# Optimization experiments

Hardware: AMD Instinct MI355X
Metric: run time of the kernel (lower is better)

The kernel has to match this reference:

```python
"""Two consecutive layers of a hybrid autoregressive decoder trunk.

Each layer: pre-RMSNorm -> one combined input projection whose columns are
partitioned into an HGRN2 head group (gated linear recurrence with state
expansion, chunkwise form) and an NSA head group (compressed / selected /
sliding-window attention with gates, QK-norm, rotary) -> concatenation over
head groups -> one output projection -> residual; then pre-RMSNorm -> SwiGLU
FFN -> residual.

Input  x: (BATCH, SEQ, D_MODEL) float32
Output  : (BATCH, SEQ, D_MODEL)
"""
import jax, jax.numpy as jnp
from jax import lax
import numpy as np

D_MODEL = 1024
BATCH = 32
SEQ = 2048
DEPTH = 2

HG_HEADS = 4
HG_DIM = 128
HG_WIDTH = HG_HEADS * HG_DIM
HG_CHUNK = 64
NSA_HEADS = 8
NSA_KV_HEADS = 2
NSA_GROUP = NSA_HEADS // NSA_KV_HEADS
NSA_DIM = 64
NSA_WIDTH = NSA_HEADS * NSA_DIM
NSA_KV_WIDTH = NSA_KV_HEADS * NSA_DIM
CMP_LEN = 32
CMP_STRIDE = 16
CMP_HIDDEN = 256
SLC_LEN = 64
SLC_TOP = 16
SLC_QBLOCK = 32
WINDOW = 512
SWA_QBLOCK = 128
N_BRANCH = 3
MIX_WIDTH = HG_WIDTH + NSA_WIDTH
D_FF = ((8 * D_MODEL + 3 * 256 - 1) // (3 * 256)) * 256
ROPE_THETA = 10000.0
RMS_EPS = 1e-6
NEG = -1e30
FORCED_SCORE = 1e9
IN_SPLITS = (HG_WIDTH, HG_WIDTH, HG_WIDTH, HG_WIDTH, NSA_WIDTH,
             NSA_KV_WIDTH, NSA_KV_WIDTH, NSA_KV_WIDTH, NSA_KV_WIDTH, NSA_KV_WIDTH, NSA_KV_WIDTH,
             NSA_HEADS * N_BRANCH)
IN_WIDTH = sum(IN_SPLITS)
IN_SPLIT_POINTS = tuple(int(v) for v in np.cumsum(IN_SPLITS)[:-1])


def rms_norm(x, gain):
    xf = x.astype(jnp.float32)
    y = xf * lax.rsqrt(jnp.mean(xf * xf, axis=-1, keepdims=True) + RMS_EPS)
    return (y * gain.astype(jnp.float32)).astype(x.dtype)


def rope(x, pos):
    half = x.shape[-1] // 2
    freqs = ROPE_THETA ** (-jnp.arange(half, dtype=jnp.float32) / half)
    ang = pos.astype(jnp.float32)[:, None] * freqs[None, :]
    cos = jnp.cos(ang)[:, None, :]
    sin = jnp.sin(ang)[:, None, :]
    xf = x.astype(jnp.float32)
    x1, x2 = xf[..., :half], xf[..., half:]
    return jnp.concatenate([x1 * cos - x2 * sin, x1 * sin + x2 * cos], axis=-1).astype(x.dtype)


def hgrn2_mixer(q, f_logit, i, g, lower_bound, g_norm):
    B, T, _ = q.shape
    dt = q.dtype
    n_chunk = T // HG_CHUNK
    lb = lower_bound.astype(jnp.float32)
    f = lb + (1.0 - lb) * jax.nn.sigmoid(f_logit.astype(jnp.float32))
    log_f = jnp.log(f)
    k = 1.0 - f
    qf = jax.nn.silu(q.astype(jnp.float32))
    v = i.astype(jnp.float32)

    def to_chunks(a):
        return a.reshape(B, n_chunk, HG_CHUNK, HG_HEADS, HG_DIM).transpose(1, 0, 3, 2, 4)

    causal = jnp.tril(jnp.ones((HG_CHUNK, HG_CHUNK), dtype=bool))[:, :, None]

    def step(S, xs):
        qc, kc, vc, lfc = xs
        b = jnp.cumsum(lfc, axis=2)
        diff = b[:, :, :, None, :] - b[:, :, None, :, :]
        decay = jnp.exp(jnp.where(causal, diff, -jnp.inf))
        A = jnp.einsum('bhtd,bhsd,bhtsd->bhts', qc, kc, decay)
        o = (jnp.einsum('bhts,bhsv->bhtv', A, vc)
             + jnp.einsum('bhtd,bhdv->bhtv', qc * jnp.exp(b), S))
        b_last = b[:, :, -1:, :]
        S = (jnp.exp(b_last[:, :, 0, :])[..., None] * S
             + jnp.einsum('bhsd,bhsv->bhdv', kc * jnp.exp(b_last - b), vc))
        return S, o

    S0 = jnp.zeros((B, HG_HEADS, HG_DIM, HG_DIM), jnp.float32)
    _, o = lax.scan(step, S0, (to_chunks(qf), to_chunks(k), to_chunks(v), to_chunks(log_f)))
    o = o.transpose(1, 0, 3, 2, 4).reshape(B, T, HG_HEADS, HG_DIM)
    o = rms_norm(o, g_norm) * jax.nn.silu(g.astype(jnp.float32).reshape(B, T, HG_HEADS, HG_DIM))
    return o.reshape(B, T, HG_WIDTH).astype(dt)


def compress(a, pe, w1, w2):
    B, T, G, d = a.shape
    R = CMP_LEN // CMP_STRIDE
    n_cmp = (T - CMP_LEN) // CMP_STRIDE + 1
    seg = a.reshape(B, T // CMP_STRIDE, CMP_STRIDE, G, d)
    blocks = jnp.concatenate([seg[:, r:r + n_cmp] for r in range(R)], axis=2)
    blocks = blocks + pe[None, None, :, None, :]
    flat = blocks.transpose(0, 1, 3, 2, 4).reshape(B, n_cmp, G, CMP_LEN * d)
    return jax.nn.silu(flat @ w1) @ w2


def cmp_to_slc_matrix(T):
    n_cmp = (T - CMP_LEN) // CMP_STRIDE + 1
    n_slc = T // SLC_LEN
    c_start = np.arange(n_cmp) * CMP_STRIDE
    c_end = c_start + CMP_LEN - 1
    s_start = np.arange(n_slc) * SLC_LEN
    s_end = s_start + SLC_LEN - 1
    M = (c_start[:, None] <= s_end[None, :]) & (c_end[:, None] >= s_start[None, :])
    return jnp.asarray(M.astype(np.float32))


def nsa_mixer(q, k_cmp, v_cmp, k_slc, v_slc, k_swa, v_swa, gate_logit, q_gain, k_gain,
              pe_k, w1_k, w2_k, pe_v, w1_v, w2_v):
    B, T, _ = q.shape
    dt = q.dtype
    H, G, Hg, d = NSA_HEADS, NSA_KV_HEADS, NSA_GROUP, NSA_DIM
    pos = jnp.arange(T)
    scale = d ** -0.5
    qr = rope(rms_norm(q.reshape(B, T, H, d), q_gain), pos)
    qg = qr.reshape(B, T, G, Hg, d)

    def kv_heads(a):
        return a.reshape(B, T, G, d)

    kc = compress(kv_heads(k_cmp), pe_k, w1_k, w2_k)
    vc = compress(kv_heads(v_cmp), pe_v, w1_v, w2_v)
    n_cmp = kc.shape[1]
    cmp_end = jnp.arange(n_cmp) * CMP_STRIDE + CMP_LEN - 1
    kc = rope(rms_norm(kc, k_gain[0]), cmp_end)
    s = jnp.einsum('btghd,bngd->bghtn', qg, kc).astype(jnp.float32) * scale
    m_cmp = cmp_end[None, :] <= pos[:, None]
    p_cmp = jax.nn.softmax(jnp.where(m_cmp, s, NEG), axis=-1) * m_cmp
    o_cmp = jnp.einsum('bghtn,bngd->btghd', p_cmp.astype(dt), vc)

    n_slc = T // SLC_LEN
    imp = jnp.einsum('bghtn,nj->bgtj', p_cmp, cmp_to_slc_matrix(T))
    blk = jnp.arange(n_slc)
    cur = pos // SLC_LEN
    forced = (blk[None, :] == 0) | (blk[None, :] == cur[:, None]) | (blk[None, :] == cur[:, None] - 1)
    causal_blk = blk[None, :] <= cur[:, None]
    score = jnp.where(forced, FORCED_SCORE, jnp.where(causal_blk, imp, NEG))
    top = min(SLC_TOP, n_slc)
    _, idx = lax.top_k(score, top)

    ks = rope(rms_norm(kv_heads(k_slc), k_gain[1]), pos)
    kb = ks.reshape(B, n_slc, SLC_LEN, G, d).transpose(0, 3, 1, 2, 4)
    vb = kv_heads(v_slc).reshape(B, n_slc, SLC_LEN, G, d).transpose(0, 3, 1, 2, 4)
    nq = T // SLC_QBLOCK
    q_blocks = qg.reshape(B, nq, SLC_QBLOCK, G, Hg, d).transpose(1, 0, 3, 4, 2, 5)
    idx_blocks = idx.reshape(B, G, nq, SLC_QBLOCK, top).transpose(2, 0, 1, 3, 4)
    t_blocks = pos.reshape(nq, SLC_QBLOCK)
    bi = jnp.arange(B)[:, None, None, None]
    gi = jnp.arange(G)[None, :, None, None]
    tok = jnp.arange(SLC_LEN)

    def slc_block(xs):
        qb, ib, tb = xs
        kg = kb[bi, gi, ib]
        vg = vb[bi, gi, ib]
        sb = jnp.einsum('bghqd,bgqnsd->bghqns', qb, kg).astype(jnp.float32) * scale
        kpos = ib[..., None] * SLC_LEN + tok
        mb = (kpos <= tb[None, None, :, None, None])[:, :, None]
        sb = jnp.where(mb, sb, NEG)
        pb = jax.nn.softmax(sb.reshape(B, G, Hg, SLC_QBLOCK, -1), axis=-1).reshape(sb.shape)
        return jnp.einsum('bghqns,bgqnsd->bghqd', pb.astype(dt), vg)

    o_slc = lax.map(slc_block, (q_blocks, idx_blocks, t_blocks))
    o_slc = o_slc.transpose(1, 0, 4, 2, 3, 5).reshape(B, T, G, Hg, d)

    kw = rope(rms_norm(kv_heads(k_swa), k_gain[2]), pos)
    vw = kv_heads(v_swa)
    kpad = jnp.pad(kw, ((0, 0), (WINDOW, 0), (0, 0), (0, 0)))
    vpad = jnp.pad(vw, ((0, 0), (WINDOW, 0), (0, 0), (0, 0)))
    nw = T // SWA_QBLOCK
    span = WINDOW + SWA_QBLOCK
    qw_blocks = qg.reshape(B, nw, SWA_QBLOCK, G, Hg, d).transpose(1, 0, 3, 4, 2, 5)

    def swa_block(xs):
        qb, n = xs
        start = n * SWA_QBLOCK
        kblk = lax.dynamic_slice_in_dim(kpad, start, span, axis=1)
        vblk = lax.dynamic_slice_in_dim(vpad, start, span, axis=1)
        tq = start + jnp.arange(SWA_QBLOCK)
        tk = start - WINDOW + jnp.arange(span)
        mw = (tk[None, :] <= tq[:, None]) & (tk[None, :] > tq[:, None] - WINDOW) & (tk[None, :] >= 0)
        sw = jnp.einsum('bghqd,bkgd->bghqk', qb, kblk).astype(jnp.float32) * scale
        pw = jax.nn.softmax(jnp.where(mw, sw, NEG), axis=-1)
        return jnp.einsum('bghqk,bkgd->bghqd', pw.astype(dt), vblk)

    o_swa = lax.map(swa_block, (qw_blocks, jnp.arange(nw)))
    o_swa = o_swa.transpose(1, 0, 4, 2, 3, 5).reshape(B, T, G, Hg, d)

    gate = jax.nn.sigmoid(gate_logit.astype(jnp.float32)).reshape(B, T, G, Hg, N_BRANCH)
    o = (gate[..., 0:1] * o_cmp.astype(jnp.float32)
         + gate[..., 1:2] * o_slc.astype(jnp.float32)
         + gate[..., 2:3] * o_swa.astype(jnp.float32))
    return o.reshape(B, T, NSA_WIDTH).astype(dt)


def setup_inputs(seed: int = 0) -> dict:
    key = jax.random.key(seed)
    ks = jax.random.split(key, 20)

    def dense(k, shape, fan_in):
        return jax.random.normal(k, shape, jnp.float32) * fan_in ** -0.5

    def gain(k, shape):
        return 1.0 + 0.05 * jax.random.normal(k, shape, jnp.float32)

    return {
        'x': jax.random.normal(ks[0], (BATCH, SEQ, D_MODEL), jnp.float32),
        'w_in': dense(ks[1], (DEPTH, D_MODEL, IN_WIDTH), D_MODEL),
        'w_out': dense(ks[2], (DEPTH, MIX_WIDTH, D_MODEL), MIX_WIDTH),
        'hg_lb_logits': 0.1 * jax.random.normal(ks[3], (DEPTH, HG_WIDTH), jnp.float32),
        'hg_gnorm': gain(ks[4], (DEPTH, HG_DIM)),
        'q_gain': gain(ks[5], (DEPTH, NSA_DIM)),
        'k_gain': gain(ks[6], (DEPTH, N_BRANCH, NSA_DIM)),
        'cmp_pe_k': 0.1 * jax.random.normal(ks[7], (DEPTH, CMP_LEN, NSA_DIM), jnp.float32),
        'cmp_w1_k': dense(ks[8], (DEPTH, CMP_LEN * NSA_DIM, CMP_HIDDEN), CMP_LEN * NSA_DIM),
        'cmp_w2_k': dense(ks[9], (DEPTH, CMP_HIDDEN, NSA_DIM), CMP_HIDDEN),
        'cmp_pe_v': 0.1 * jax.random.normal(ks[10], (DEPTH, CMP_LEN, NSA_DIM), jnp.float32),
        'cmp_w1_v': dense(ks[11], (DEPTH, CMP_LEN * NSA_DIM, CMP_HIDDEN), CMP_LEN * NSA_DIM),
        'cmp_w2_v': dense(ks[12], (DEPTH, CMP_HIDDEN, NSA_DIM), CMP_HIDDEN),
        'w_ffn_in': dense(ks[13], (DEPTH, D_MODEL, 2 * D_FF), D_MODEL),
        'w_ffn_out': dense(ks[14], (DEPTH, D_FF, D_MODEL), D_FF),
        'norm_mix': gain(ks[15], (DEPTH, D_MODEL)),
        'norm_ffn': gain(ks[16], (DEPTH, D_MODEL)),
    }


def reference(x, w_in, w_out, hg_lb_logits, hg_gnorm, q_gain, k_gain,
              cmp_pe_k, cmp_w1_k, cmp_w2_k, cmp_pe_v, cmp_w1_v, cmp_w2_v,
              w_ffn_in, w_ffn_out, norm_mix, norm_ffn):
    lb = jnp.cumsum(jax.nn.softmax(hg_lb_logits.astype(jnp.float32), axis=0), axis=0)
    lb = lb - lb[0:1]
    h = x
    for l in range(DEPTH):
        xn = rms_norm(h, norm_mix[l])
        proj = xn @ w_in[l]
        (hq, hf, hi, hg, nq, kc, vc, ksl, vsl, ksw, vsw, ngate) = jnp.split(proj, IN_SPLIT_POINTS, axis=-1)
        o_hg = hgrn2_mixer(hq, hf, hi, hg, lb[l], hg_gnorm[l])
        o_nsa = nsa_mixer(nq, kc, vc, ksl, vsl, ksw, vsw, ngate, q_gain[l], k_gain[l],
                          cmp_pe_k[l], cmp_w1_k[l], cmp_w2_k[l], cmp_pe_v[l], cmp_w1_v[l], cmp_w2_v[l])
        mix = jnp.concatenate([o_hg, o_nsa], axis=-1)
        h = h + mix @ w_out[l]
        xn = rms_norm(h, norm_ffn[l])
        gu = xn @ w_ffn_in[l]
        g_ff, u_ff = gu[..., :D_FF], gu[..., D_FF:]
        h = h + (jax.nn.silu(g_ff) * u_ff) @ w_ffn_out[l]
    return h
```

## Files before the change

### kernel.hip

```cpp
#include <hip/hip_runtime.h>
#include <hip/hip_cooperative_groups.h>
#include <cstdio>
#include <cstdint>
namespace cg = cooperative_groups;
namespace pg8 {
#define PG8_LAS __attribute__((address_space(3)))
typedef unsigned short bf16_t;
typedef short bf16x8 __attribute__((ext_vector_type(8)));
typedef float f32x4 __attribute__((ext_vector_type(4)));
typedef unsigned u32x4 __attribute__((ext_vector_type(4)));
constexpr int BM = 256, BK = 64, HALF = 128, HTB = HALF * BK * 2  , STAGE_BYTES = 8 * HTB, NXCD = 8, WGM = 8;

__host__ __device__ __forceinline__ int lds_byte(int r, int c) { const int st = (r >> 4) * 2 + (c >> 5), rr = r & 15, cc = c & 31, ob = rr * 64 + cc * 2; return st * 1024 + (ob ^ (((ob >> 9) & 1) << 5)); }
__host__ __device__ __forceinline__ void stage_rc(int b, int& R, int& C) { const int st = b / 1024, sb = b % 1024, swz = sb ^ (((sb >> 9) & 1) << 5); R = (st >> 1) * 16 + swz / 64; C = (st & 1) * 32 + (swz % 64) / 2; }
__host__ __device__ __forceinline__ int perm32(int rho) { const int n = rho >> 4, i = rho & 15; return 8 * (i >> 2) + 4 * n + (i & 3); }

struct Unit { int pm, pn; };
struct Gemm { const bf16_t* A; const bf16_t* Bt; int M, N, K; };

struct StaticOrder {
    int nM, nN, nwg, G, c;
    __host__ __device__ void init(int M, int N, int G_, int c_) { nM = M / BM; nN = N / BM; nwg = nM * nN; G = G_; c = c_; }
    __host__ __device__ bool next(int i, Unit& u) const {
        const long L = (long)i * G + c; if (L >= nwg) return false;
        int wgid = (int)L; { const int q = nwg / NXCD, r = nwg % NXCD, xcd = wgid % NXCD, off = wgid / NXCD; wgid = (xcd < r ? xcd * (q + 1) : r * (q + 1) + (xcd - r) * q) + off; }
        const int nig = WGM * nN, gid = wgid / nig, fm = gid * WGM, gsz = (nM - fm) < WGM ? (nM - fm) : WGM;
        u.pm = fm + ((wgid % nig) % gsz); u.pn = (wgid % nig) / gsz; return true;
    }
    __device__ __forceinline__ void a_ready(const Unit&) const {}
    __device__ __forceinline__ void done(const Unit&) const {}
};

__device__ __forceinline__ unsigned cvt_pk_bf16(float lo, float hi) { unsigned r; asm volatile("v_cvt_pk_bf16_f32 %0, %1, %2" : "=v"(r) : "v"(lo), "v"(hi)); return r; }
typedef float f32x2 __attribute__((ext_vector_type(2)));
template <class Epi, class Sched, bool ALIGN_EPI = false, bool SP2 = false>
__device__ __forceinline__ void gemm_phase(PG8_LAS unsigned char* lds, const Gemm g, const Sched& S, const Epi& E, const int tid) {
    const int wid = __builtin_amdgcn_readfirstlane(tid >> 6), lane = tid & 63, wr = wid >> 2, wc = wid & 3, fr = lane & 15, fq = lane >> 4;
    const int K = g.K, nt = K / BK;
    unsigned voffA[2], voffB[2];
#pragma unroll
    for (int i = 0; i < 2; ++i) { int R, C; stage_rc(tid * 16 + i * 8192, R, C); const int Rb = Epi::PERM ? ((R & ~31) + perm32(R & 31)) : R;
        voffA[i] = (unsigned)(R * K + C) * 2u; voffB[i] = (unsigned)(Rb * K + C) * 2u; }
    const size_t kstep = (size_t)(BK * 2);
    const size_t hstep = (size_t)HALF * K * 2;
    const size_t tstep = 2 * hstep;
    const unsigned ldsw = (unsigned)wid * 1024u;
    const int aoff = lds_byte(wr * 64 + fr, fq * 8), boff = lds_byte(wc * 32 + fr, fq * 8);
#define PG8_SA(b, h) (((b) * 2 + (h)) * HTB)
#define PG8_SB(b, h) ((4 + (b) * 2 + (h)) * HTB)
#define PG8_STAGE(bufoff, gbase, voff) do { _Pragma("unroll") for (int _i = 0; _i < 2; ++_i) \
        __builtin_amdgcn_global_load_lds((const unsigned*)((const char*)(gbase) + (voff)[_i]), (PG8_LAS unsigned*)(lds + (bufoff) + ldsw + _i * 8192), 16, 0, 0); } while (0)
#define PG8_LDA(dst, b, h) do { _Pragma("unroll") for (int m = 0; m < 4; ++m) _Pragma("unroll") for (int k = 0; k < 2; ++k) dst[m][k] = *(const PG8_LAS bf16x8*)(lds + PG8_SA(b, h) + aoff + m * 2048 + k * 1024); } while (0)
#define PG8_LDB(dst, b, h) do { _Pragma("unroll") for (int n = 0; n < 2; ++n) _Pragma("unroll") for (int k = 0; k < 2; ++k) dst[n][k] = *(const PG8_LAS bf16x8*)(lds + PG8_SB(b, h) + boff + n * 2048 + k * 1024); } while (0)
#define PG8_MMA(ai, bj, At, Bt) do { __builtin_amdgcn_s_setprio(1); _Pragma("unroll") for (int m = 0; m < 4; ++m) _Pragma("unroll") for (int n = 0; n < 2; ++n) _Pragma("unroll") for (int k = 0; k < 2; ++k) \
        acc[ai][bj][m][n] = __builtin_amdgcn_mfma_f32_16x16x32_bf16(Bt[n][k], At[m][k], acc[ai][bj][m][n], 0, 0, 0); __builtin_amdgcn_s_setprio(0); } while (0)
#define PG8_WAIT_V(n) asm volatile("s_waitcnt vmcnt(" #n ")" ::: "memory")
#define PG8_WAIT_L(n) asm volatile("s_waitcnt lgkmcnt(" #n ")" ::: "memory")
#define PG8_BAR __builtin_amdgcn_s_barrier()
#define PG8_SCHED __builtin_amdgcn_sched_barrier(0)
    Unit cur, nxt; int ui = 0;
    if (!S.next(0, cur)) return;
    f32x4 acc[2][2][4][2];
#pragma unroll
    for (int a = 0; a < 2; ++a)
#pragma unroll
        for (int b = 0; b < 2; ++b)
#pragma unroll
            for (int m = 0; m < 4; ++m)
#pragma unroll
                for (int n = 0; n < 2; ++n) acc[a][b][m][n] = (f32x4){0.f, 0.f, 0.f, 0.f};
    bf16x8 At[4][2], B0[2][2], B1[2][2];
    const char* cA = (const char*)g.A + (size_t)cur.pm * tstep; const char* cB = (const char*)g.Bt + (size_t)cur.pn * tstep;
    S.a_ready(cur);
    if constexpr (SP2) {
        PG8_STAGE(PG8_SB(0, 0), cB, voffB); PG8_STAGE(PG8_SB(0, 1), cB + hstep, voffB); PG8_STAGE(PG8_SA(0, 0), cA, voffA); PG8_STAGE(PG8_SA(0, 1), cA + hstep, voffA);
        if (wr == 1) PG8_BAR;
        PG8_WAIT_V(2); PG8_BAR;
        PG8_STAGE(PG8_SB(1, 0), cB + kstep, voffB); PG8_STAGE(PG8_SA(1, 0), cA + kstep, voffA); PG8_STAGE(PG8_SB(1, 1), cB + hstep + kstep, voffB);
        PG8_WAIT_V(6); PG8_BAR;
    } else {
        PG8_STAGE(PG8_SB(0, 0), cB, voffB); PG8_STAGE(PG8_SA(0, 0), cA, voffA); PG8_STAGE(PG8_SB(0, 1), cB + hstep, voffB); PG8_STAGE(PG8_SA(0, 1), cA + hstep, voffA);
        if (wr == 1) PG8_BAR;
        PG8_WAIT_V(4); PG8_BAR;
        PG8_STAGE(PG8_SB(1, 0), cB + kstep, voffB); PG8_STAGE(PG8_SA(1, 0), cA + kstep, voffA); PG8_STAGE(PG8_SB(1, 1), cB + hstep + kstep, voffB);
        PG8_WAIT_V(6); PG8_BAR;
    }
    for (;;) {
        const bool has_next = S.next(ui + 1, nxt);
        const char* nA = has_next ? (const char*)g.A + (size_t)nxt.pm * tstep : cA; const char* nB = has_next ? (const char*)g.Bt + (size_t)nxt.pn * tstep : cB;
        for (int t = 0; t < nt; t += 2) {
            const bool last = (t == nt - 2);
            const char* a1 = cA + (size_t)(t + 1) * kstep;
            const char* a2 = last ? nA : cA + (size_t)(t + 2) * kstep; const char* b2 = last ? nB : cB + (size_t)(t + 2) * kstep;
            const char* a3 = a2 + kstep; const char* b3 = b2 + kstep;
            if (last && has_next) S.a_ready(nxt);
            if constexpr (SP2) {
            PG8_LDB(B0, 0, 0); PG8_LDB(B1, 0, 1); PG8_SCHED; PG8_LDA(At, 0, 0); PG8_STAGE(PG8_SA(1, 1), a1 + hstep, voffA);
            PG8_WAIT_V(8); PG8_WAIT_L(0); PG8_BAR; PG8_MMA(0, 0, At, B0); PG8_MMA(0, 1, At, B1); PG8_BAR; PG8_SCHED;
            PG8_LDA(At, 0, 1); PG8_STAGE(PG8_SB(0, 0), b2, voffB); PG8_STAGE(PG8_SB(0, 1), b2 + hstep, voffB); PG8_STAGE(PG8_SA(0, 0), a2, voffA);
            PG8_WAIT_V(8); PG8_WAIT_L(0); PG8_BAR; PG8_MMA(1, 0, At, B0); PG8_MMA(1, 1, At, B1); PG8_BAR; PG8_SCHED;
            PG8_LDB(B0, 1, 0); PG8_LDB(B1, 1, 1); PG8_SCHED; PG8_LDA(At, 1, 0); PG8_STAGE(PG8_SA(0, 1), a2 + hstep, voffA);
            PG8_WAIT_V(8); PG8_WAIT_L(0); PG8_BAR; PG8_MMA(0, 0, At, B0); PG8_MMA(0, 1, At, B1); PG8_BAR; PG8_SCHED;
            PG8_LDA(At, 1, 1); PG8_STAGE(PG8_SB(1, 0), b3, voffB); PG8_STAGE(PG8_SB(1, 1), b3 + hstep, voffB); PG8_STAGE(PG8_SA(1, 0), a3, voffA);
            PG8_WAIT_V(8); PG8_WAIT_L(0); PG8_BAR; PG8_MMA(1, 0, At, B0); PG8_MMA(1, 1, At, B1); PG8_BAR; PG8_SCHED;
            } else {
            PG8_LDB(B0, 0, 0); PG8_SCHED; PG8_LDA(At, 0, 0); PG8_STAGE(PG8_SA(1, 1), a1 + hstep, voffA);
            PG8_WAIT_L(8); PG8_BAR; PG8_WAIT_L(0); PG8_MMA(0, 0, At, B0); PG8_BAR; PG8_SCHED;
            PG8_LDB(B1, 0, 1); PG8_STAGE(PG8_SB(0, 0), b2, voffB);
            PG8_BAR; PG8_WAIT_L(0); PG8_MMA(0, 1, At, B1); PG8_BAR;
            PG8_LDA(At, 0, 1); PG8_STAGE(PG8_SA(0, 0), a2, voffA);
            PG8_BAR; PG8_WAIT_L(0); PG8_MMA(1, 0, At, B0); PG8_BAR; PG8_SCHED;
            PG8_STAGE(PG8_SB(0, 1), b2 + hstep, voffB);
            PG8_WAIT_V(6); PG8_BAR; PG8_MMA(1, 1, At, B1); PG8_BAR;
            PG8_LDB(B0, 1, 0); PG8_SCHED; PG8_LDA(At, 1, 0); PG8_STAGE(PG8_SA(0, 1), a2 + hstep, voffA);
            PG8_WAIT_L(8); PG8_BAR; PG8_WAIT_L(0); PG8_MMA(0, 0, At, B0); PG8_BAR; PG8_SCHED;
            PG8_LDB(B1, 1, 1); PG8_STAGE(PG8_SB(1, 0), b3, voffB);
            PG8_BAR; PG8_WAIT_L(0); PG8_MMA(0, 1, At, B1); PG8_BAR;
            PG8_LDA(At, 1, 1); PG8_STAGE(PG8_SA(1, 0), a3, voffA);
            PG8_BAR; PG8_WAIT_L(0); PG8_MMA(1, 0, At, B0); PG8_BAR; PG8_SCHED;
            PG8_STAGE(PG8_SB(1, 1), b3 + hstep, voffB);
            PG8_WAIT_V(6); PG8_BAR; PG8_MMA(1, 1, At, B1); PG8_BAR;
            }
        }
        if constexpr (ALIGN_EPI) { if (wr == 0) PG8_BAR; }
        if constexpr (!Epi::AFTER_DRAIN) { E(acc, cur, wr, wc, fr, fq); S.done(cur); }
        if (!has_next) break;
#pragma unroll
        for (int a = 0; a < 2; ++a)
#pragma unroll
            for (int b = 0; b < 2; ++b)
#pragma unroll
                for (int m = 0; m < 4; ++m)
#pragma unroll
                    for (int n = 0; n < 2; ++n) acc[a][b][m][n] = (f32x4){0.f, 0.f, 0.f, 0.f};
        cur = nxt; cA = nA; cB = nB; ++ui;
        if constexpr (ALIGN_EPI) { if (wr == 1) PG8_BAR; }
    }
    PG8_WAIT_V(0);
    if constexpr (!ALIGN_EPI) { if (wr == 0) PG8_BAR; }
    PG8_BAR;
    if constexpr (Epi::AFTER_DRAIN) { E.fused(acc, cur, wr, wc, fr, fq, lds, wid, lane); S.done(cur); }
#undef PG8_SA
#undef PG8_SB
#undef PG8_STAGE
#undef PG8_LDA
#undef PG8_LDB
#undef PG8_MMA
#undef PG8_WAIT_V
#undef PG8_WAIT_L
#undef PG8_BAR
#undef PG8_SCHED
}
}

#ifndef NSA_ZERO
#define NSA_ZERO 0
#endif

#define LAS __attribute__((address_space(3)))
typedef unsigned short bf16_t;
typedef short bf16x8 __attribute__((ext_vector_type(8)));
typedef short bf16x4 __attribute__((ext_vector_type(4)));
typedef float f32x4 __attribute__((ext_vector_type(4)));
typedef unsigned u32x4 __attribute__((ext_vector_type(4)));
typedef unsigned u32x2 __attribute__((ext_vector_type(2)));

constexpr int BATCH = 32, T = 2048, M = BATCH * T, DM = 1024, DEPTH = 2;
constexpr int NPROJ = 3584, INW = 3352, DFF = 2816;
constexpr int C_HQ = 0, C_HF = 512, C_HI = 1024, C_HG = 1536, C_NQ = 2048, C_KC = 2560, C_VC = 2688, C_KS = 2816, C_VS = 2944, C_KW = 3072, C_VW = 3200, C_GT = 3328;
constexpr float RMS_EPS = 1e-6f;
constexpr size_t MiB = 1u << 20;
constexpr size_t WS_CTL = 0, WS_WIN = 1 * MiB, WS_WOUT = 15 * MiB, WS_WFFI = 19 * MiB, WS_WFFO = 41 * MiB, WS_W1T = 52 * MiB, WS_W2T = 56 * MiB;
constexpr size_t WS_XN = 64 * MiB, WS_MIX = 192 * MiB, WS_LOGF = 320 * MiB, WS_PROJ = 448 * MiB, WS_QN = 896 * MiB;
constexpr size_t WS_KS = WS_XN, WS_KW = WS_XN + 16 * MiB, WS_VST = WS_XN + 32 * MiB, WS_VWT = WS_XN + 48 * MiB, WS_KC = WS_XN + 64 * MiB, WS_VCT = WS_XN + 65 * MiB, WS_END = 960 * MiB;
constexpr int LDS_BYTES = 143360;
constexpr int NTHREADS = 512;

struct Params { const float* in[17]; float* out; unsigned char* ws; int ph_lo, ph_hi; };

__device__ __forceinline__ float bf2f(bf16_t v) { return __uint_as_float(((unsigned)v) << 16); }
__device__ __forceinline__ unsigned pk2(float lo, float hi) { return pg8::cvt_pk_bf16(lo, hi); }
__device__ __forceinline__ bf16_t f2bf(float f) { return (bf16_t)(pk2(f, 0.f) & 0xffffu); }
__device__ __forceinline__ float wave_sum(float v) {
#pragma unroll
    for (int o = 1; o < 64; o <<= 1) v += __shfl_xor(v, o);
    return v;
}
__device__ __forceinline__ float fast_sigmoid(float x) { return __builtin_amdgcn_rcpf(1.f + __expf(-x)); }
__device__ __forceinline__ float fast_silu(float x) { return x * fast_sigmoid(x); }
#define LDS_WAIT() asm volatile("s_waitcnt lgkmcnt(0)" ::: "memory")
#define MFMA16(a, b, c) __builtin_amdgcn_mfma_f32_16x16x32_bf16((a), (b), (c), 0, 0, 0)

struct EpiProj {
    static constexpr bool PERM = true, AFTER_DRAIN = false;
    bf16_t* P; float* LOGF; const float* lb;
    __device__ __forceinline__ void operator()(const f32x4 (&acc)[2][2][4][2], const pg8::Unit& u, int wr, int wc, int fr, int fq) const {
        const int row0 = u.pm * 256 + wr * 64 + fr;
        const int col0 = u.pn * 256 + wc * 32 + 8 * fq;
        if (u.pn == 2 || u.pn == 3) {
#pragma unroll
            for (int bj = 0; bj < 2; ++bj) {
                const int cc = col0 + bj * 128 - C_HF;
                const f32x4 l0 = *(const f32x4*)(lb + cc), l1 = *(const f32x4*)(lb + cc + 4);
#pragma unroll
                for (int ai = 0; ai < 2; ++ai)
#pragma unroll
                    for (int m = 0; m < 4; ++m) {
                        const f32x4 z0 = acc[ai][bj][m][0], z1 = acc[ai][bj][m][1];
                        f32x4 o0, o1;
#pragma unroll
                        for (int e = 0; e < 4; ++e) {
                            const float s0 = 1.f / (1.f + expf(-z0[e])), s1 = 1.f / (1.f + expf(-z1[e]));
                            o0[e] = logf(l0[e] + (1.f - l0[e]) * s0); o1[e] = logf(l1[e] + (1.f - l1[e]) * s1);
                        }
                        float* dst = LOGF + (size_t)(row0 + ai * 128 + m * 16) * 512 + cc;
                        *(f32x4*)dst = o0; *(f32x4*)(dst + 4) = o1;
                    }
            }
        } else {
#pragma unroll
            for (int ai = 0; ai < 2; ++ai)
#pragma unroll
                for (int m = 0; m < 4; ++m) {
                    bf16_t* rowp = P + (size_t)(row0 + ai * 128 + m * 16) * NPROJ + col0;
#pragma unroll
                    for (int bj = 0; bj < 2; ++bj) {
                        const f32x4 v0 = acc[ai][bj][m][0], v1 = acc[ai][bj][m][1];
                        u32x4 w; w.x = pk2(v0[0], v0[1]); w.y = pk2(v0[2], v0[3]); w.z = pk2(v1[0], v1[1]); w.w = pk2(v1[2], v1[3]);
                        *(u32x4*)(rowp + bj * 128) = w;
                    }
                }
        }
    }
};
struct EpiRes {
    static constexpr bool PERM = true, AFTER_DRAIN = false;
    const float* base; float* out;
    __device__ __forceinline__ void operator()(const f32x4 (&acc)[2][2][4][2], const pg8::Unit& u, int wr, int wc, int fr, int fq) const {
        const int row0 = u.pm * 256 + wr * 64 + fr;
        const int col0 = u.pn * 256 + wc * 32 + 8 * fq;
#pragma unroll
        for (int ai = 0; ai < 2; ++ai)
#pragma unroll
            for (int m = 0; m < 4; ++m) {
                const size_t off = (size_t)(row0 + ai * 128 + m * 16) * DM + col0;
#pragma unroll
                for (int bj = 0; bj < 2; ++bj) {
                    const f32x4 b0 = *(const f32x4*)(base + off + bj * 128), b1 = *(const f32x4*)(base + off + bj * 128 + 4);
                    *(f32x4*)(out + off + bj * 128) = b0 + acc[ai][bj][m][0];
                    *(f32x4*)(out + off + bj * 128 + 4) = b1 + acc[ai][bj][m][1];
                }
            }
    }
};
struct EpiSwiGLU {
    static constexpr bool PERM = true, AFTER_DRAIN = false;
    bf16_t* A;
    __device__ __forceinline__ void operator()(const f32x4 (&acc)[2][2][4][2], const pg8::Unit& u, int wr, int wc, int fr, int fq) const {
        const int row0 = u.pm * 256 + wr * 64 + fr;
        const int col0 = u.pn * 128 + wc * 32 + 8 * fq;
#pragma unroll
        for (int ai = 0; ai < 2; ++ai)
#pragma unroll
            for (int m = 0; m < 4; ++m) {
                const f32x4 g0 = acc[ai][0][m][0], g1 = acc[ai][0][m][1], u0 = acc[ai][1][m][0], u1 = acc[ai][1][m][1];
                float r[8];
#pragma unroll
                for (int e = 0; e < 4; ++e) { r[e] = fast_silu(g0[e]) * u0[e]; r[4 + e] = fast_silu(g1[e]) * u1[e]; }
                u32x4 w; w.x = pk2(r[0], r[1]); w.y = pk2(r[2], r[3]); w.z = pk2(r[4], r[5]); w.w = pk2(r[6], r[7]);
                *(u32x4*)(A + (size_t)(row0 + ai * 128 + m * 16) * DFF + col0) = w;
            }
    }
};

__device__ __forceinline__ void transpose_item(const float* __restrict__ W, int K, int N, int nblk, bf16_t* WT, int mode, LAS float* scr, int item, int lane) {
    const int kb = item / nblk, nb = item % nblk, k0 = 64 * kb, n0 = 32 * nb;
    const int n = n0 + (lane & 31);
#pragma unroll 8
    for (int i = 0; i < 32; ++i) { const int kk = 2 * i + (lane >> 5); scr[kk * 33 + (lane & 31)] = (n < N) ? W[(size_t)(k0 + kk) * N + n] : 0.f; }
    LDS_WAIT();
    const int c = lane & 7;
#pragma unroll
    for (int j = 0; j < 4; ++j) {
        const int nl = (lane >> 3) + 8 * j, nn = n0 + nl;
        int row = nn;
        if (mode == 1) row = (nn < DFF) ? ((nn >> 7) * 256 + (nn & 127)) : ((((nn - DFF) >> 7) * 256) + 128 + ((nn - DFF) & 127));
        const LAS float* s = scr + (8 * c) * 33 + nl;
        u32x4 o; o.x = pk2(s[0 * 33], s[1 * 33]); o.y = pk2(s[2 * 33], s[3 * 33]); o.z = pk2(s[4 * 33], s[5 * 33]); o.w = pk2(s[6 * 33], s[7 * 33]);
        *(u32x4*)(WT + (size_t)row * K + k0 + 8 * c) = o;
    }
    LDS_WAIT();
}
__device__ __forceinline__ void rms_row_to_bf16(const float* xrow, const float* gain, bf16_t* orow, int lane) {
    const f32x4* xr = (const f32x4*)xrow + lane;
    const f32x4* gr = (const f32x4*)gain + lane;
    f32x4 v[4]; float s = 0.f;
#pragma unroll
    for (int j = 0; j < 4; ++j) { v[j] = xr[64 * j]; s += (v[j].x * v[j].x + v[j].y * v[j].y) + (v[j].z * v[j].z + v[j].w * v[j].w); }
    const float rstd = 1.f / sqrtf(wave_sum(s) * (1.f / DM) + RMS_EPS);
    unsigned long long* o8 = (unsigned long long*)orow + lane;
#pragma unroll
    for (int j = 0; j < 4; ++j) { const f32x4 g = gr[64 * j];
        o8[64 * j] = (unsigned long long)pk2(v[j].x * rstd * g.x, v[j].y * rstd * g.y) | ((unsigned long long)pk2(v[j].z * rstd * g.z, v[j].w * rstd * g.w) << 32); }
}
__device__ __forceinline__ void norm_phase(const float* src, const float* gain, bf16_t* XN, int gw, int NGW, int lane) {
    for (int m = gw; m < M; m += NGW) rms_row_to_bf16(src + (size_t)m * DM, gain, XN + (size_t)m * DM, lane);
}
__device__ __forceinline__ void prologue_phase(const Params& p, LAS unsigned char* lds, int gw, int NGW, int wave, int lane) {
    LAS float* scr = (LAS float*)(lds + wave * 16384);
    unsigned char* ws = p.ws;
    constexpr int I_IN = 16 * 112, I_OUT = 16 * 32, I_FFI = 16 * 176, I_FFO = 44 * 32, I_W1 = 32 * 8, I_W2 = 4 * 2;
    constexpr int PER_LAYER = I_IN + I_OUT + I_FFI + I_FFO + 2 * I_W1 + 2 * I_W2;
    for (int it = gw; it < DEPTH * PER_LAYER; it += NGW) {
        const int l = it / PER_LAYER; int r = it % PER_LAYER;
        if (r < I_IN) { transpose_item(p.in[1] + (size_t)l * DM * INW, DM, INW, 112, (bf16_t*)(ws + WS_WIN) + (size_t)l * NPROJ * DM, 0, scr, r, lane); continue; } r -= I_IN;
        if (r < I_OUT) { transpose_item(p.in[2] + (size_t)l * DM * DM, DM, DM, 32, (bf16_t*)(ws + WS_WOUT) + (size_t)l * DM * DM, 0, scr, r, lane); continue; } r -= I_OUT;
        if (r < I_FFI) { transpose_item(p.in[13] + (size_t)l * DM * 2 * DFF, DM, 2 * DFF, 176, (bf16_t*)(ws + WS_WFFI) + (size_t)l * 2 * DFF * DM, 1, scr, r, lane); continue; } r -= I_FFI;
        if (r < I_FFO) { transpose_item(p.in[14] + (size_t)l * DFF * DM, DFF, DM, 32, (bf16_t*)(ws + WS_WFFO) + (size_t)l * DM * DFF, 0, scr, r, lane); continue; } r -= I_FFO;
        if (r < I_W1) { transpose_item(p.in[8] + (size_t)l * 2048 * 256, 2048, 256, 8, (bf16_t*)(ws + WS_W1T) + (size_t)(l * 2 + 0) * 256 * 2048, 0, scr, r, lane); continue; } r -= I_W1;
        if (r < I_W1) { transpose_item(p.in[11] + (size_t)l * 2048 * 256, 2048, 256, 8, (bf16_t*)(ws + WS_W1T) + (size_t)(l * 2 + 1) * 256 * 2048, 0, scr, r, lane); continue; } r -= I_W1;
        if (r < I_W2) { transpose_item(p.in[9] + (size_t)l * 256 * 64, 256, 64, 2, (bf16_t*)(ws + WS_W2T) + (size_t)(l * 2 + 0) * 64 * 256, 0, scr, r, lane); continue; } r -= I_W2;
        transpose_item(p.in[12] + (size_t)l * 256 * 64, 256, 64, 2, (bf16_t*)(ws + WS_W2T) + (size_t)(l * 2 + 1) * 64 * 256, 0, scr, r, lane);
    }
    if (gw == 0) {
        unsigned* ctl = (unsigned*)(ws + WS_CTL);
        if (lane < 2) ctl[64 * lane] = 0u;
        float* LB = (float*)(ws + WS_CTL + 4096);
        for (int c = lane; c < 512; c += 64) { const float l0 = p.in[3][c], l1 = p.in[3][512 + c]; LB[c] = 0.f; LB[512 + c] = 1.f / (1.f + expf(l0 - l1)); }
    }
    norm_phase(p.in[0], p.in[15], (bf16_t*)(ws + WS_XN), gw, NGW, lane);
}

constexpr float ROPE_C = 0.41524101186092034f;
constexpr float QSCALE = 0.125f * 1.4426950408889634f;
__device__ __forceinline__ void prep_item(const Params& p, int l, int item, LAS unsigned char* lds, int tid, int wave, int lane) {
    const int b = item >> 5, tc = item & 31, m0 = b * T + tc * 64;
    unsigned char* ws = p.ws;
    const bf16_t* PROJ = (const bf16_t*)(ws + WS_PROJ);
    LAS bf16_t* Vt = (LAS bf16_t*)lds;
#pragma unroll
    for (int k = 0; k < 4; ++k) {
        const int c = tid + 512 * k, token = c >> 5, part = c & 31;
        const int col = part < 16 ? C_VS + part * 8 : C_VW + (part - 16) * 8;
        const u32x4 v = *(const u32x4*)(PROJ + (size_t)(m0 + token) * NPROJ + col);
        *(LAS u32x4*)(Vt + token * 264 + part * 8) = v;
    }
    {
        const int i = lane & 31, hf = lane >> 5;
        const float freq = exp2f(-(float)i * ROPE_C);
        const float* qg = p.in[5] + l * 64; const float* kg = p.in[6] + l * 192;
        const float gq1 = qg[i], gq2 = qg[i + 32], gs1 = kg[64 + i], gs2 = kg[96 + i], gw1 = kg[128 + i], gw2 = kg[160 + i];
        bf16_t* QN = (bf16_t*)(ws + WS_QN); bf16_t* KS = (bf16_t*)(ws + WS_KS); bf16_t* KW = (bf16_t*)(ws + WS_KW);
        for (int tl = 0; tl < 8; ++tl) {
            const int token = 8 * wave + tl, t = tc * 64 + token;
            float sn, cs; sincosf((float)t * freq, &sn, &cs);
            const bf16_t* row = PROJ + (size_t)(m0 + token) * NPROJ;
#pragma unroll
            for (int k = 0; k < 6; ++k) {
                const int hd = 2 * k + hf;
                const int col = hd < 8 ? C_NQ + hd * 64 : (hd < 10 ? C_KS + (hd - 8) * 64 : C_KW + (hd - 10) * 64);
                const float x1 = bf2f(row[col + i]), x2 = bf2f(row[col + 32 + i]);
                float ss = x1 * x1 + x2 * x2;
                ss += __shfl_xor(ss, 1); ss += __shfl_xor(ss, 2); ss += __shfl_xor(ss, 4); ss += __shfl_xor(ss, 8); ss += __shfl_xor(ss, 16);
                const float rstd = 1.f / sqrtf(ss * (1.f / 64.f) + RMS_EPS);
                const float g1 = hd < 8 ? gq1 : (hd < 10 ? gs1 : gw1), g2 = hd < 8 ? gq2 : (hd < 10 ? gs2 : gw2);
                const float sc = hd < 8 ? QSCALE : 1.f;
                const float y1 = x1 * rstd * g1, y2 = x2 * rstd * g2;
                const float o1 = (y1 * cs - y2 * sn) * sc, o2 = (y1 * sn + y2 * cs) * sc;
                bf16_t* dst;
                if (hd < 8) dst = QN + (((size_t)(b * 2 + (hd >> 2)) * T + t) * 4 + (hd & 3)) * 64;
                else if (hd < 10) dst = KS + ((size_t)(b * 2 + (hd - 8)) * T + t) * 64;
                else dst = KW + ((size_t)(b * 2 + (hd - 10)) * T + t) * 64;
                dst[i] = f2bf(o1); dst[i + 32] = f2bf(o2);
            }
        }
    }
    __syncthreads();
    {
        const int r = tid >> 1, h2 = tid & 1, typ = r >> 7, g = (r >> 6) & 1, d = r & 63;
        bf16_t* dst = (bf16_t*)(ws + (typ ? WS_VWT : WS_VST)) + ((size_t)(b * 2 + g) * 64 + d) * T + tc * 64 + 32 * h2;
#pragma unroll
        for (int q4 = 0; q4 < 4; ++q4) {
            unsigned w[4];
#pragma unroll
            for (int k = 0; k < 4; ++k) {
                const unsigned lo = Vt[(32 * h2 + 8 * q4 + 2 * k) * 264 + r], hi = Vt[(32 * h2 + 8 * q4 + 2 * k + 1) * 264 + r];
                w[k] = lo | (hi << 16);
            }
            *(u32x4*)(dst + 8 * q4) = (u32x4){w[0], w[1], w[2], w[3]};
        }
    }
    __syncthreads();
}

__device__ __forceinline__ void compress_item(const Params& p, int l, int ci, LAS unsigned char* lds, int tid, int wave, int lane) {
    const int half = ci & 1, kv = (ci >> 1) & 1, bg = ci >> 2, b = bg >> 1, g = bg & 1;
    const int quad = lane >> 4, r16 = lane & 15;
    unsigned char* ws = p.ws;
    const bf16_t* src = (const bf16_t*)(ws + WS_PROJ) + (size_t)b * T * NPROJ + (kv ? C_VC : C_KC) + g * 64;
    const float* pe = p.in[kv ? 10 : 7] + l * 32 * 64;
    const bf16_t* W1T = (const bf16_t*)(ws + WS_W1T) + (size_t)(l * 2 + kv) * 256 * 2048;
    const bf16_t* W2T = (const bf16_t*)(ws + WS_W2T) + (size_t)(l * 2 + kv) * 64 * 256;
    LAS bf16_t* As = (LAS bf16_t*)lds;
    LAS bf16_t* Bs = (LAS bf16_t*)(lds + 9216);
    LAS bf16_t* Hs = (LAS bf16_t*)(lds + 46080);
    LAS float* Os = (LAS float*)(lds + 79872);
    f32x4 acc[4][2];
#pragma unroll
    for (int mt = 0; mt < 4; ++mt) { acc[mt][0] = (f32x4){0.f, 0.f, 0.f, 0.f}; acc[mt][1] = (f32x4){0.f, 0.f, 0.f, 0.f}; }
    const int ar = tid >> 3, ach = tid & 7, n_a = 64 * half + ar;
    for (int ls = 0; ls < 32; ++ls) {
        int tok = 16 * n_a + ls; tok = tok > T - 1 ? T - 1 : tok;
        const u32x4 raw = *(const u32x4*)(src + (size_t)tok * NPROJ + ach * 8);
        const f32x4 pe0 = *(const f32x4*)(pe + ls * 64 + ach * 8), pe1 = *(const f32x4*)(pe + ls * 64 + ach * 8 + 4);
        u32x4 o;
        o.x = pk2(__uint_as_float(raw.x << 16) + pe0[0], __uint_as_float(raw.x & 0xffff0000u) + pe0[1]);
        o.y = pk2(__uint_as_float(raw.y << 16) + pe0[2], __uint_as_float(raw.y & 0xffff0000u) + pe0[3]);
        o.z = pk2(__uint_as_float(raw.z << 16) + pe1[0], __uint_as_float(raw.z & 0xffff0000u) + pe1[1]);
        o.w = pk2(__uint_as_float(raw.w << 16) + pe1[2], __uint_as_float(raw.w & 0xffff0000u) + pe1[3]);
        *(LAS u32x4*)(As + ar * 72 + ach * 8) = o;
#pragma unroll
        for (int k = 0; k < 4; ++k) {
            const int j = ar + 64 * k;
            const u32x4 wv = *(const u32x4*)(W1T + (size_t)j * 2048 + ls * 64 + ach * 8);
            *(LAS u32x4*)(Bs + j * 72 + ach * 8) = wv;
        }
        __syncthreads();
#pragma unroll
        for (int kb = 0; kb < 2; ++kb) {
            bf16x8 bfr[2];
#pragma unroll
            for (int nt = 0; nt < 2; ++nt) bfr[nt] = *(const LAS bf16x8*)(Bs + (32 * wave + 16 * nt + r16) * 72 + 32 * kb + 8 * quad);
#pragma unroll
            for (int mt = 0; mt < 4; ++mt) {
                const bf16x8 a = *(const LAS bf16x8*)(As + (16 * mt + r16) * 72 + 32 * kb + 8 * quad);
#pragma unroll
                for (int nt = 0; nt < 2; ++nt) acc[mt][nt] = MFMA16(a, bfr[nt], acc[mt][nt]);
            }
        }
        __syncthreads();
    }
#pragma unroll
    for (int mt = 0; mt < 4; ++mt)
#pragma unroll
        for (int nt = 0; nt < 2; ++nt)
#pragma unroll
            for (int e = 0; e < 4; ++e) { const float x = acc[mt][nt][e]; Hs[(16 * mt + 4 * quad + e) * 264 + 32 * wave + 16 * nt + r16] = f2bf(x / (1.f + expf(-x))); }
    __syncthreads();
    {
        const int mt = wave >> 1;
        f32x4 o2[2]; o2[0] = (f32x4){0.f, 0.f, 0.f, 0.f}; o2[1] = (f32x4){0.f, 0.f, 0.f, 0.f};
#pragma unroll
        for (int kb = 0; kb < 8; ++kb) {
            const bf16x8 a = *(const LAS bf16x8*)(Hs + (16 * mt + r16) * 264 + 32 * kb + 8 * quad);
#pragma unroll
            for (int dd = 0; dd < 2; ++dd) {
                const int dt = 2 * (wave & 1) + dd;
                const bf16x8 bw = *(const bf16x8*)(W2T + (size_t)(16 * dt + r16) * 256 + 32 * kb + 8 * quad);
                o2[dd] = MFMA16(a, bw, o2[dd]);
            }
        }
#pragma unroll
        for (int dd = 0; dd < 2; ++dd)
#pragma unroll
            for (int e = 0; e < 4; ++e) Os[(16 * mt + 4 * quad + e) * 65 + 16 * (2 * (wave & 1) + dd) + r16] = o2[dd][e];
    }
    __syncthreads();
    if (kv == 0) {
        const int row = tid >> 3, sub = tid & 7, n = 64 * half + row;
        float x1[4], x2[4], ss = 0.f;
#pragma unroll
        for (int k = 0; k < 4; ++k) { x1[k] = Os[row * 65 + 4 * sub + k]; x2[k] = Os[row * 65 + 32 + 4 * sub + k]; ss += x1[k] * x1[k] + x2[k] * x2[k]; }
        ss += __shfl_xor(ss, 1); ss += __shfl_xor(ss, 2); ss += __shfl_xor(ss, 4);
        const float rstd = 1.f / sqrtf(ss * (1.f / 64.f) + RMS_EPS);
        const float* kg = p.in[6] + l * 192;
        const float pos = (float)(16 * n + 31);
        bf16_t* dst = (bf16_t*)(ws + WS_KC) + ((size_t)bg * 128 + n) * 64;
#pragma unroll
        for (int k = 0; k < 4; ++k) {
            const int i = 4 * sub + k;
            float sn, cs; sincosf(pos * exp2f(-(float)i * ROPE_C), &sn, &cs);
            const float y1 = x1[k] * rstd * kg[i], y2 = x2[k] * rstd * kg[i + 32];
            float o1 = y1 * cs - y2 * sn, o2v = y1 * sn + y2 * cs;
            if (n >= 127) { o1 = 0.f; o2v = 0.f; }
            dst[i] = f2bf(o1); dst[i + 32] = f2bf(o2v);
        }
    } else {
        const int d = tid >> 3, sub = tid & 7;
        float v[8];
#pragma unroll
        for (int k = 0; k < 8; ++k) { const int r = 8 * sub + k, n = 64 * half + r; v[k] = (n >= 127) ? 0.f : Os[r * 65 + d]; }
        u32x4 o; o.x = pk2(v[0], v[1]); o.y = pk2(v[2], v[3]); o.z = pk2(v[4], v[5]); o.w = pk2(v[6], v[7]);
        *(u32x4*)((bf16_t*)(ws + WS_VCT) + ((size_t)bg * 64 + d) * 128 + 64 * half + 8 * sub) = o;
    }
    __syncthreads();
}

__device__ __forceinline__ void hgrn_item(const Params& p, int l, int item, LAS unsigned char* lds, int tid, int wave, int lane) {
    const int b = item >> 2, h = item & 3;
    const int quad = lane >> 4, r16 = lane & 15;
    unsigned char* ws = p.ws;
    const bf16_t* PROJ = (const bf16_t*)(ws + WS_PROJ);
    const float* LOGF = (const float*)(ws + WS_LOGF);
    bf16_t* MIX = (bf16_t*)(ws + WS_MIX);
    const float* gnorm = p.in[4] + l * 128;
    LAS bf16_t* Qt = (LAS bf16_t*)lds;
    LAS bf16_t* Kt = (LAS bf16_t*)(lds + 17408);
    LAS float* Ob = (LAS float*)lds;
    LAS bf16_t* Qh = (LAS bf16_t*)(lds + 34816);
    LAS bf16_t* KhT = (LAS bf16_t*)(lds + 52224);
    LAS bf16_t* VT = (LAS bf16_t*)(lds + 70656);
    LAS bf16_t* As = (LAS bf16_t*)(lds + 89088);
    LAS bf16_t* ST = (LAS bf16_t*)(lds + 98304);
    LAS float* TOT = (LAS float*)(lds + 133120);
    LAS float* DEC = (LAS float*)(lds + 135168);
    const int d = tid & 127, seg = tid >> 7;
    for (int i = tid; i < 34816 / 16; i += NTHREADS) ((LAS u32x4*)ST)[i] = (u32x4){0u, 0u, 0u, 0u};
    f32x4 S[8];
#pragma unroll
    for (int vt = 0; vt < 8; ++vt) S[vt] = (f32x4){0.f, 0.f, 0.f, 0.f};
    __syncthreads();
    for (int c = 0; c < 32; ++c) {
        const int m0 = b * T + c * 64;
        float bl[16], qs[16], lf[16];
        {
            float cum = 0.f;
#pragma unroll
            for (int r = 0; r < 16; ++r) {
                const int row = seg * 16 + r;
                const bf16_t* pr = PROJ + (size_t)(m0 + row) * NPROJ + h * 128 + d;
                lf[r] = LOGF[(size_t)(m0 + row) * 512 + h * 128 + d];
                const float q = bf2f(pr[C_HQ]);
                qs[r] = q / (1.f + __expf(-q));
                VT[d * 72 + row] = pr[C_HI];
                cum += lf[r]; bl[r] = cum;
            }
            TOT[seg * 128 + d] = cum;
        }
        __syncthreads();
        {
            const float t0 = TOT[d], t1 = TOT[128 + d], t2 = TOT[256 + d], t3 = TOT[384 + d];
            const float off = seg == 0 ? 0.f : (seg == 1 ? t0 : (seg == 2 ? t0 + t1 : t0 + t1 + t2));
            const float bmid = t0 + t1, blast = (t0 + t1) + (t2 + t3);
            if (seg == 0) DEC[d] = __expf(blast);
#pragma unroll
            for (int r = 0; r < 16; ++r) {
                const int row = seg * 16 + r;
                const float bb = off + bl[r];
                const float k = -expm1f(lf[r]);
                Qt[row * 136 + d] = f2bf(qs[r] * __expf(bb - bmid));
                Kt[row * 136 + d] = f2bf(k * __expf(bmid - bb));
                Qh[row * 136 + d] = f2bf(qs[r] * __expf(bb));
                KhT[d * 72 + row] = f2bf(k * __expf(blast - bb));
            }
        }
        __syncthreads();
        {
            const int tt = wave >> 1, st0 = 2 * (wave & 1);
            f32x4 a2[2]; a2[0] = (f32x4){0.f, 0.f, 0.f, 0.f}; a2[1] = (f32x4){0.f, 0.f, 0.f, 0.f};
#pragma unroll
            for (int kb = 0; kb < 4; ++kb) {
                const bf16x8 a = *(const LAS bf16x8*)(Qt + (16 * tt + r16) * 136 + 32 * kb + 8 * quad);
#pragma unroll
                for (int j = 0; j < 2; ++j) { const bf16x8 bq = *(const LAS bf16x8*)(Kt + (16 * (st0 + j) + r16) * 136 + 32 * kb + 8 * quad); a2[j] = MFMA16(a, bq, a2[j]); }
            }
#pragma unroll
            for (int j = 0; j < 2; ++j)
#pragma unroll
                for (int e = 0; e < 4; ++e) { const int t = 16 * tt + 4 * quad + e, s = 16 * (st0 + j) + r16; As[t * 72 + s] = f2bf(s <= t ? a2[j][e] : 0.f); }
        }
        __syncthreads();
        {
            const int tt = wave & 3, vt0 = 4 * (wave >> 2);
            f32x4 o4[4];
#pragma unroll
            for (int j = 0; j < 4; ++j) o4[j] = (f32x4){0.f, 0.f, 0.f, 0.f};
#pragma unroll
            for (int kb = 0; kb < 2; ++kb) {
                const bf16x8 a = *(const LAS bf16x8*)(As + (16 * tt + r16) * 72 + 32 * kb + 8 * quad);
#pragma unroll
                for (int j = 0; j < 4; ++j) { const bf16x8 bv = *(const LAS bf16x8*)(VT + (16 * (vt0 + j) + r16) * 72 + 32 * kb + 8 * quad); o4[j] = MFMA16(a, bv, o4[j]); }
            }
#pragma unroll
            for (int kb = 0; kb < 4; ++kb) {
                const bf16x8 a = *(const LAS bf16x8*)(Qh + (16 * tt + r16) * 136 + 32 * kb + 8 * quad);
#pragma unroll
                for (int j = 0; j < 4; ++j) { const bf16x8 bs = *(const LAS bf16x8*)(ST + (16 * (vt0 + j) + r16) * 136 + 32 * kb + 8 * quad); o4[j] = MFMA16(a, bs, o4[j]); }
            }
#pragma unroll
            for (int j = 0; j < 4; ++j)
#pragma unroll
                for (int e = 0; e < 4; ++e) Ob[(16 * tt + 4 * quad + e) * 132 + 16 * (vt0 + j) + r16] = o4[j][e];
        }
        {
            const f32x4 dec = *(const LAS f32x4*)(DEC + 16 * wave + 4 * quad);
#pragma unroll
            for (int vt = 0; vt < 8; ++vt) S[vt] = S[vt] * dec;
#pragma unroll
            for (int kb = 0; kb < 2; ++kb) {
                const bf16x8 a = *(const LAS bf16x8*)(KhT + (16 * wave + r16) * 72 + 32 * kb + 8 * quad);
#pragma unroll
                for (int vt = 0; vt < 8; ++vt) { const bf16x8 bv = *(const LAS bf16x8*)(VT + (16 * vt + r16) * 72 + 32 * kb + 8 * quad); S[vt] = MFMA16(a, bv, S[vt]); }
            }
        }
        __syncthreads();
#pragma unroll
        for (int vt = 0; vt < 8; ++vt) { u32x2 w; w.x = pk2(S[vt][0], S[vt][1]); w.y = pk2(S[vt][2], S[vt][3]); *(LAS u32x2*)(ST + (16 * vt + r16) * 136 + 16 * wave + 4 * quad) = w; }
        {
            const int row = tid >> 3, sub = tid & 7;
            float ov[16], ss = 0.f;
#pragma unroll
            for (int k = 0; k < 16; ++k) { ov[k] = Ob[row * 132 + 16 * sub + k]; ss += ov[k] * ov[k]; }
            ss += __shfl_xor(ss, 1); ss += __shfl_xor(ss, 2); ss += __shfl_xor(ss, 4);
            const float rstd = 1.f / sqrtf(ss * (1.f / 128.f) + RMS_EPS);
            const bf16_t* gp = PROJ + (size_t)(m0 + row) * NPROJ + C_HG + h * 128 + 16 * sub;
            const u32x4 g0 = *(const u32x4*)gp, g1 = *(const u32x4*)(gp + 8);
            const unsigned gw[8] = {g0.x, g0.y, g0.z, g0.w, g1.x, g1.y, g1.z, g1.w};
            unsigned w[8];
#pragma unroll
            for (int k = 0; k < 8; ++k) {
                const float ga = __uint_as_float(gw[k] << 16), gb = __uint_as_float(gw[k] & 0xffff0000u);
                const float ra = ov[2 * k] * rstd * gnorm[16 * sub + 2 * k] * (ga / (1.f + __expf(-ga)));
                const float rb = ov[2 * k + 1] * rstd * gnorm[16 * sub + 2 * k + 1] * (gb / (1.f + __expf(-gb)));
                w[k] = pk2(ra, rb);
            }
            bf16_t* dst = MIX + (size_t)(m0 + row) * DM + h * 128 + 16 * sub;
            *(u32x4*)dst = (u32x4){w[0], w[1], w[2], w[3]}; *(u32x4*)(dst + 8) = (u32x4){w[4], w[5], w[6], w[7]};
        }
        __syncthreads();
    }
}

__device__ __forceinline__ void hgrn_item_naive(const Params& p, int l, int item, LAS unsigned char* lds, int tid, int wave, int lane) {
    const int b = item >> 2, h = item & 3;
    unsigned char* ws = p.ws;
    const bf16_t* PROJ = (const bf16_t*)(ws + WS_PROJ);
    const float* LOGF = (const float*)(ws + WS_LOGF);
    bf16_t* MIX = (bf16_t*)(ws + WS_MIX);
    const float* gnorm = p.in[4] + l * 128;
    LAS float* Ob = (LAS float*)lds;
    LAS float* Fq = (LAS float*)(lds + 33792);
    LAS float* Ff = (LAS float*)(lds + 66560);
    LAS float* Pp = (LAS float*)(lds + 99328);
    const int v = tid & 127, dg = tid >> 7;
    float S[32];
#pragma unroll
    for (int i = 0; i < 32; ++i) S[i] = 0.f;
    for (int c = 0; c < 32; ++c) {
        const int m0 = b * T + c * 64;
        float vv[16];
        {
            const int d = tid & 127, seg = tid >> 7;
#pragma unroll
            for (int r = 0; r < 16; ++r) {
                const int row = seg * 16 + r;
                const bf16_t* pr = PROJ + (size_t)(m0 + row) * NPROJ + h * 128 + d;
                const float lf = LOGF[(size_t)(m0 + row) * 512 + h * 128 + d];
                const float q = bf2f(pr[C_HQ]);
                Fq[row * 128 + d] = q / (1.f + expf(-q));
                Ff[row * 128 + d] = expf(lf);
            }
        }
        __syncthreads();
        for (int t = 0; t < 64; ++t) {
            const float vt = bf2f(PROJ[(size_t)(m0 + t) * NPROJ + C_HI + h * 128 + v]);
            float part = 0.f;
#pragma unroll
            for (int i4 = 0; i4 < 8; ++i4) {
                const f32x4 f4 = *(const LAS f32x4*)(Ff + t * 128 + dg * 32 + 4 * i4);
                const f32x4 q4 = *(const LAS f32x4*)(Fq + t * 128 + dg * 32 + 4 * i4);
#pragma unroll
                for (int e = 0; e < 4; ++e) { const int i = 4 * i4 + e; S[i] = f4[e] * S[i] + (1.f - f4[e]) * vt; part += q4[e] * S[i]; }
            }
            Pp[(t & 1) * 512 + dg * 128 + v] = part;
            __syncthreads();
            if (dg == 0) Ob[t * 132 + v] = (Pp[(t & 1) * 512 + v] + Pp[(t & 1) * 512 + 128 + v]) + (Pp[(t & 1) * 512 + 256 + v] + Pp[(t & 1) * 512 + 384 + v]);
        }
        __syncthreads();
        {
            const int row = tid >> 3, sub = tid & 7;
            float ov[16], ss = 0.f;
#pragma unroll
            for (int k = 0; k < 16; ++k) { ov[k] = Ob[row * 132 + 16 * sub + k]; ss += ov[k] * ov[k]; }
            ss += __shfl_xor(ss, 1); ss += __shfl_xor(ss, 2); ss += __shfl_xor(ss, 4);
            const float rstd = 1.f / sqrtf(ss * (1.f / 128.f) + RMS_EPS);
            const bf16_t* gp = PROJ + (size_t)(m0 + row) * NPROJ + C_HG + h * 128 + 16 * sub;
            bf16_t* dst = MIX + (size_t)(m0 + row) * DM + h * 128 + 16 * sub;
#pragma unroll
            for (int k = 0; k < 16; ++k) { const float ga = bf2f(gp[k]); dst[k] = f2bf(ov[k] * rstd * gnorm[16 * sub + k] * (ga / (1.f + expf(-ga)))); }
        }
        __syncthreads();
    }
}

template <bool DUAL, class F>
__device__ __forceinline__ void naive_gemm(const bf16_t* A, int K, const float* W, int ldw, int ncols, int dual_off, LAS unsigned char* lds, int bid, int G, int tid, const F& store) {
    LAS float* As = (LAS float*)lds;
    LAS float* Bs = (LAS float*)(lds + 8448);
    LAS float* Bs2 = (LAS float*)(lds + 8448 + 16384);
    const int nct = (ncols + 127) / 128, ntiles = (M / 64) * nct;
    const int tr = tid >> 5, tc = tid & 31;
    for (int tile = bid; tile < ntiles; tile += G) {
        const int rt = tile / nct, ct = tile % nct, r0 = rt * 64, c0 = ct * 128;
        float acc[4][4], acc2[4][4];
#pragma unroll
        for (int i = 0; i < 4; ++i)
#pragma unroll
            for (int j = 0; j < 4; ++j) { acc[i][j] = 0.f; acc2[i][j] = 0.f; }
        for (int k0 = 0; k0 < K; k0 += 32) {
            __syncthreads();
#pragma unroll
            for (int q = 0; q < 4; ++q) { const int e = tid + 512 * q, r = e >> 5, kk = e & 31; As[r * 33 + kk] = bf2f(A[(size_t)(r0 + r) * K + k0 + kk]); }
#pragma unroll
            for (int q = 0; q < 8; ++q) { const int e = tid + 512 * q, kk = e >> 7, c = e & 127; const int col = c0 + c;
                Bs[kk * 128 + c] = (col < ncols) ? W[(size_t)(k0 + kk) * ldw + col] : 0.f;
                if (DUAL) Bs2[kk * 128 + c] = (col < ncols) ? W[(size_t)(k0 + kk) * ldw + dual_off + col] : 0.f; }
            __syncthreads();
            for (int kk = 0; kk < 32; ++kk) {
                float a[4], b[4], b2[4];
#pragma unroll
                for (int i = 0; i < 4; ++i) a[i] = As[(4 * tr + i) * 33 + kk];
#pragma unroll
                for (int j = 0; j < 4; ++j) { b[j] = Bs[kk * 128 + tc + 32 * j]; b2[j] = DUAL ? Bs2[kk * 128 + tc + 32 * j] : 0.f; }
#pragma unroll
                for (int i = 0; i < 4; ++i)
#pragma unroll
                    for (int j = 0; j < 4; ++j) { acc[i][j] += a[i] * b[j]; if (DUAL) acc2[i][j] += a[i] * b2[j]; }
            }
        }
#pragma unroll
        for (int i = 0; i < 4; ++i)
#pragma unroll
            for (int j = 0; j < 4; ++j) { const int col = c0 + tc + 32 * j; if (col < ncols) store(r0 + 4 * tr + i, col, acc[i][j], acc2[i][j]); }
    }
    __syncthreads();
}
struct StProj { bf16_t* P; float* LOGF; const float* lb;
    __device__ __forceinline__ void operator()(int row, int col, float v, float) const {
        if (col >= C_HF && col < C_HI) { const float l = lb[col - C_HF]; const float s = 1.f / (1.f + expf(-v)); LOGF[(size_t)row * 512 + col - C_HF] = logf(l + (1.f - l) * s); }
        else P[(size_t)row * NPROJ + col] = f2bf(v); } };
struct StRes { const float* base; float* out;
    __device__ __forceinline__ void operator()(int row, int col, float v, float) const { out[(size_t)row * DM + col] = base[(size_t)row * DM + col] + v; } };
struct StSwi { bf16_t* A;
    __device__ __forceinline__ void operator()(int row, int col, float g, float u) const { A[(size_t)row * DFF + col] = f2bf(g / (1.f + expf(-g)) * u); } };

template <int MODE>
__device__ __forceinline__ void attn_tile(const LAS bf16_t* Ks, const LAS bf16_t* Vs, const bf16x8 (&qf)[2][2], f32x4 (&o)[2][4], float (&mrow)[2], float (&lrow)[2],
                                          const int (&tk)[2], const unsigned (&selm)[2], int j, int quad, int r16) {
#pragma unroll
    for (int rt = 0; rt < 2; ++rt) {
        f32x4 s[4];
#pragma unroll
        for (int kt = 0; kt < 4; ++kt) {
            s[kt] = (f32x4){0.f, 0.f, 0.f, 0.f};
#pragma unroll
            for (int kb = 0; kb < 2; ++kb) {
                const bf16x8 a = *(const LAS bf16x8*)(Ks + (16 * kt + r16) * 72 + 32 * kb + 8 * quad);
                s[kt] = MFMA16(a, qf[rt][kb], s[kt]);
            }
        }
        const bool blk = (MODE == 1) ? (((selm[rt] >> j) & 1u) != 0u) : true;
        const int kbase = 64 * j + 4 * quad;
        const int hi = blk ? tk[rt] : -1;
        const int lo = (MODE == 2) ? tk[rt] - 512 : -1;
        float mx = -1e30f;
#pragma unroll
        for (int kt = 0; kt < 4; ++kt)
#pragma unroll
            for (int e = 0; e < 4; ++e) {
                const int kpos = kbase + 16 * kt + e;
                const bool v = (kpos <= hi) && (kpos > lo);
                s[kt][e] = v ? s[kt][e] : -1e30f;
                mx = fmaxf(mx, s[kt][e]);
            }
        mx = fmaxf(mx, __shfl_xor(mx, 16)); mx = fmaxf(mx, __shfl_xor(mx, 32));
        const float mnew = fmaxf(mrow[rt], mx);
        const float alpha = __builtin_amdgcn_exp2f(mrow[rt] - mnew);
        mrow[rt] = mnew;
        float rs = 0.f;
#pragma unroll
        for (int kt = 0; kt < 4; ++kt)
#pragma unroll
            for (int e = 0; e < 4; ++e) { const float pv = (s[kt][e] > -1e29f) ? __builtin_amdgcn_exp2f(s[kt][e] - mnew) : 0.f; s[kt][e] = pv; rs += pv; }
        rs += __shfl_xor(rs, 16); rs += __shfl_xor(rs, 32);
        lrow[rt] = lrow[rt] * alpha + rs;
#pragma unroll
        for (int dt = 0; dt < 4; ++dt) o[rt][dt] = o[rt][dt] * alpha;
        bf16x8 pf[2];
#pragma unroll
        for (int kb2 = 0; kb2 < 2; ++kb2) {
            u32x4 w;
            w.x = pk2(s[2 * kb2][0], s[2 * kb2][1]); w.y = pk2(s[2 * kb2][2], s[2 * kb2][3]);
            w.z = pk2(s[2 * kb2 + 1][0], s[2 * kb2 + 1][1]); w.w = pk2(s[2 * kb2 + 1][2], s[2 * kb2 + 1][3]);
            pf[kb2] = __builtin_bit_cast(bf16x8, w);
        }
#pragma unroll
        for (int dt = 0; dt < 4; ++dt)
#pragma unroll
            for (int kb2 = 0; kb2 < 2; ++kb2) {
                const u32x2 v0 = *(const LAS u32x2*)(Vs + (16 * dt + r16) * 136 + 32 * kb2 + 4 * quad);
                const u32x2 v1 = *(const LAS u32x2*)(Vs + (16 * dt + r16) * 136 + 32 * kb2 + 16 + 4 * quad);
                const bf16x8 vf = __builtin_bit_cast(bf16x8, ((u32x4){v0.x, v0.y, v1.x, v1.y}));
                o[rt][dt] = MFMA16(vf, pf[kb2], o[rt][dt]);
            }
    }
}

template <int MODE>
__device__ __forceinline__ void attn_branch(const bf16_t* Kb, const bf16_t* VTb, LAS bf16_t* Ks, LAS bf16_t* Vs, const bf16x8 (&qf)[2][2], f32x4 (&out)[2][4],
                                            const float (&gsc)[2], const int (&tk)[2], const unsigned (&selm)[2], unsigned uni, int jlo, int jhi, int tid, int quad, int r16) {
    f32x4 o[2][4];
#pragma unroll
    for (int rt = 0; rt < 2; ++rt)
#pragma unroll
        for (int dt = 0; dt < 4; ++dt) o[rt][dt] = (f32x4){0.f, 0.f, 0.f, 0.f};
    float mrow[2] = {-1e30f, -1e30f}, lrow[2] = {0.f, 0.f};
    const int lr = tid >> 3, lc = (tid & 7) * 8;
    int j = jlo; while (j <= jhi && !((uni >> j) & 1u)) ++j;
    u32x4 kreg = (u32x4){0u, 0u, 0u, 0u}, vreg = (u32x4){0u, 0u, 0u, 0u};
    if (j <= jhi) { kreg = *(const u32x4*)(Kb + (size_t)(64 * j + lr) * 64 + lc); vreg = *(const u32x4*)(VTb + (size_t)lr * T + 64 * j + lc); }
    while (j <= jhi) {
        __syncthreads();
        *(LAS u32x4*)(Ks + lr * 72 + lc) = kreg; *(LAS u32x4*)(Vs + lr * 136 + lc) = vreg;
        int jn = j + 1; while (jn <= jhi && !((uni >> jn) & 1u)) ++jn;
        if (jn <= jhi) { kreg = *(const u32x4*)(Kb + (size_t)(64 * jn + lr) * 64 + lc); vreg = *(const u32x4*)(VTb + (size_t)lr * T + 64 * jn + lc); }
        __syncthreads();
        attn_tile<MODE>(Ks, Vs, qf, o, mrow, lrow, tk, selm, j, quad, r16);
        j = jn;
    }
#pragma unroll
    for (int rt = 0; rt < 2; ++rt) {
        const float inv = lrow[rt] > 0.f ? gsc[rt] / lrow[rt] : 0.f;
#pragma unroll
        for (int dt = 0; dt < 4; ++dt) out[rt][dt] = out[rt][dt] + o[rt][dt] * inv;
    }
}

__device__ __forceinline__ void nsa_unit(const Params& p, int l, int item, LAS unsigned char* lds, int tid, int wave, int lane) {
    const int qt = 31 - (item >> 6), bg = item & 63, b = bg >> 1, g = bg & 1, t0 = qt * 64;
    const int quad = lane >> 4, r16 = lane & 15, hh = lane & 3;
    unsigned char* ws = p.ws;
    const bf16_t* PROJ = (const bf16_t*)(ws + WS_PROJ);
    LAS bf16_t* Ks = (LAS bf16_t*)lds;
    LAS bf16_t* Vs = (LAS bf16_t*)(lds + 18432);
    LAS float* IMP = (LAS float*)(lds + 35840);
    LAS unsigned* SEL = (LAS unsigned*)(lds + 44288);
    int tk[2]; tk[0] = t0 + 8 * wave + (r16 >> 2); tk[1] = tk[0] + 4;
    bf16x8 qf[2][2];
    {
        const bf16_t* Qb = (const bf16_t*)(ws + WS_QN) + ((size_t)bg * T + t0) * 256;
#pragma unroll
        for (int rt = 0; rt < 2; ++rt)
#pragma unroll
            for (int kb = 0; kb < 2; ++kb) qf[rt][kb] = *(const bf16x8*)(Qb + (size_t)(32 * wave + 16 * rt + r16) * 64 + 32 * kb + 8 * quad);
    }
    float gt[3][2];
#pragma unroll
    for (int rt = 0; rt < 2; ++rt)
#pragma unroll
        for (int br = 0; br < 3; ++br) { const float z = bf2f(PROJ[(size_t)(b * T + tk[rt]) * NPROJ + C_GT + (g * 4 + hh) * 3 + br]); gt[br][rt] = 1.f / (1.f + __expf(-z)); }
    f32x4 out[2][4];
#pragma unroll
    for (int rt = 0; rt < 2; ++rt)
#pragma unroll
        for (int dt = 0; dt < 4; ++dt) out[rt][dt] = (f32x4){0.f, 0.f, 0.f, 0.f};
    {
        const bf16_t* KCb = (const bf16_t*)(ws + WS_KC) + (size_t)bg * 128 * 64;
        const bf16_t* VCb = (const bf16_t*)(ws + WS_VCT) + (size_t)bg * 64 * 128;
#pragma unroll
        for (int k = 0; k < 2; ++k) {
            const int c = tid + 512 * k;
            *(LAS u32x4*)(Ks + (c >> 3) * 72 + (c & 7) * 8) = *(const u32x4*)(KCb + (size_t)(c >> 3) * 64 + (c & 7) * 8);
            *(LAS u32x4*)(Vs + (c >> 4) * 136 + (c & 15) * 8) = *(const u32x4*)(VCb + (size_t)(c >> 4) * 128 + (c & 15) * 8);
        }
        __syncthreads();
#pragma unroll
        for (int rt = 0; rt < 2; ++rt) {
            f32x4 s[8];
#pragma unroll
            for (int kt = 0; kt < 8; ++kt) {
                s[kt] = (f32x4){0.f, 0.f, 0.f, 0.f};
#pragma unroll
                for (int kb = 0; kb < 2; ++kb) { const bf16x8 a = *(const LAS bf16x8*)(Ks + (16 * kt + r16) * 72 + 32 * kb + 8 * quad); s[kt] = MFMA16(a, qf[rt][kb], s[kt]); }
            }
            float mx = -1e30f;
#pragma unroll
            for (int kt = 0; kt < 8; ++kt)
#pragma unroll
                for (int e = 0; e < 4; ++e) { const int n = 16 * kt + 4 * quad + e; const bool v = (16 * n + 31 <= tk[rt]); mx = fmaxf(mx, v ? s[kt][e] : -1e30f); }
            mx = fmaxf(mx, __shfl_xor(mx, 16)); mx = fmaxf(mx, __shfl_xor(mx, 32));
            float rs = 0.f;
#pragma unroll
            for (int kt = 0; kt < 8; ++kt)
#pragma unroll
                for (int e = 0; e < 4; ++e) { const int n = 16 * kt + 4 * quad + e; const bool v = (16 * n + 31 <= tk[rt]); const float pv = v ? exp2f(s[kt][e] - mx) : 0.f; s[kt][e] = pv; rs += pv; }
            rs += __shfl_xor(rs, 16); rs += __shfl_xor(rs, 32);
            const float inv = rs > 0.f ? 1.f / rs : 0.f;
#pragma unroll
            for (int kt = 0; kt < 8; ++kt) s[kt] = s[kt] * inv;
            if (qt >= 16) {
                float sh[8];
#pragma unroll
                for (int kt = 0; kt < 8; ++kt) sh[kt] = __shfl(s[kt][3], (lane + 48) & 63);
#pragma unroll
                for (int kt = 0; kt < 8; ++kt) {
                    const float nb = quad ? sh[kt] : (kt ? sh[kt > 0 ? kt - 1 : 0] : 0.f);
                    float im = (s[kt][0] + s[kt][1]) + (s[kt][2] + s[kt][3]) + nb;
                    im += __shfl_xor(im, 1); im += __shfl_xor(im, 2);
                    if (hh == 0) IMP[(8 * wave + 4 * rt + (r16 >> 2)) * 33 + 4 * kt + quad] = im;
                }
            }
            const float gs = gt[0][rt];
#pragma unroll
            for (int dt = 0; dt < 4; ++dt) {
                f32x4 oc = (f32x4){0.f, 0.f, 0.f, 0.f};
#pragma unroll
                for (int kb2 = 0; kb2 < 4; ++kb2) {
                    u32x4 w;
                    w.x = pk2(s[2 * kb2][0], s[2 * kb2][1]); w.y = pk2(s[2 * kb2][2], s[2 * kb2][3]);
                    w.z = pk2(s[2 * kb2 + 1][0], s[2 * kb2 + 1][1]); w.w = pk2(s[2 * kb2 + 1][2], s[2 * kb2 + 1][3]);
                    const bf16x8 pfr = __builtin_bit_cast(bf16x8, w);
                    const u32x2 v0 = *(const LAS u32x2*)(Vs + (16 * dt + r16) * 136 + 32 * kb2 + 4 * quad);
                    const u32x2 v1 = *(const LAS u32x2*)(Vs + (16 * dt + r16) * 136 + 32 * kb2 + 16 + 4 * quad);
                    const bf16x8 vf = __builtin_bit_cast(bf16x8, ((u32x4){v0.x, v0.y, v1.x, v1.y}));
                    oc = MFMA16(vf, pfr, oc);
                }
                out[rt][dt] = out[rt][dt] + oc * gs;
            }
            asm volatile("" ::: "memory");
        }
    }
    unsigned selm[2], uni;
    if (qt >= 16) {
        __syncthreads();
#pragma unroll
        for (int ps = 0; ps < 4; ++ps) {
            const int token = 16 * ps + (tid >> 5), j = tid & 31;
            const float my = IMP[token * 33 + j];
            int rank = 0;
            for (int jj = 1; jj <= qt - 2; ++jj) { const float ov = IMP[token * 33 + jj]; rank += ((ov > my) || (ov == my && jj < j)) ? 1 : 0; }
            const bool sel = (j == 0) || (j == qt) || (j == qt - 1) || (j >= 1 && j <= qt - 2 && rank < 13);
            const unsigned long long bal = __ballot(sel);
            if ((lane & 31) == 0) SEL[token] = (lane < 32) ? (unsigned)bal : (unsigned)(bal >> 32);
        }
        __syncthreads();
        selm[0] = SEL[8 * wave + (r16 >> 2)]; selm[1] = SEL[8 * wave + 4 + (r16 >> 2)];
        uni = 0u;
        for (int k = 0; k < 64; ++k) uni |= SEL[k];
        uni = __builtin_amdgcn_readfirstlane(uni);
    } else { selm[0] = selm[1] = uni = (2u << qt) - 1u; }
    {
        const float gsc[2] = {gt[1][0], gt[1][1]};
        attn_branch<1>((const bf16_t*)(ws + WS_KS) + (size_t)bg * T * 64, (const bf16_t*)(ws + WS_VST) + (size_t)bg * 64 * T, Ks, Vs, qf, out, gsc, tk, selm, uni, 0, qt, tid, quad, r16);
    }
    {
        const float gsc[2] = {gt[2][0], gt[2][1]};
        attn_branch<2>((const bf16_t*)(ws + WS_KW) + (size_t)bg * T * 64, (const bf16_t*)(ws + WS_VWT) + (size_t)bg * 64 * T, Ks, Vs, qf, out, gsc, tk, selm, 0xffffffffu, qt > 8 ? qt - 8 : 0, qt, tid, quad, r16);
    }
    {
        bf16_t* MIX = (bf16_t*)(ws + WS_MIX);
#pragma unroll
        for (int rt = 0; rt < 2; ++rt)
#pragma unroll
            for (int dt = 0; dt < 4; ++dt) {
                u32x2 w; w.x = pk2(out[rt][dt][0], out[rt][dt][1]); w.y = pk2(out[rt][dt][2], out[rt][dt][3]);
                if (NSA_ZERO) { w.x = 0u; w.y = 0u; }
                *(u32x2*)(MIX + (size_t)(b * T + tk[rt]) * DM + 512 + (g * 4 + hh) * 64 + 16 * dt + 4 * quad) = w;
            }
    }
    __syncthreads();
}

#ifndef NAIVE_MASK
#define NAIVE_MASK 0
#endif
#ifndef HG_NAIVE
#define HG_NAIVE 0
#endif
#ifndef PHMASK
#define PHMASK 0x1ff
#endif
constexpr int N_PHASES = 1 + 8 * DEPTH;
__global__ void __launch_bounds__(NTHREADS) fwd_kernel(Params p) {
    extern __shared__ __attribute__((aligned(16))) unsigned char lds_raw[];
    LAS unsigned char* lds = (LAS unsigned char*)lds_raw;
    const int G = gridDim.x, NGW = G * 8;
    unsigned char* ws = p.ws;
    for (int ph = p.ph_lo; ph < p.ph_hi; ++ph) {
        if (ph > p.ph_lo) {
            asm volatile("s_waitcnt vmcnt(0)" ::: "memory");
            __syncthreads();
            cg::this_grid().sync();
            __builtin_amdgcn_fence(__ATOMIC_ACQUIRE, "agent");
            asm volatile("s_waitcnt vmcnt(0)" ::: "memory");
            __syncthreads();
        }
        int tid = threadIdx.x; asm volatile("" : "+v"(tid));
        int bid = blockIdx.x; asm volatile("" : "+s"(bid));
        const int lane = tid & 63, wave = __builtin_amdgcn_readfirstlane(tid >> 6), gw = bid * 8 + wave;
        if (ph == 0) { if (PHMASK & 1) prologue_phase(p, lds, gw, NGW, wave, lane); continue; }
        const int l = (ph - 1) >> 3, sub = (ph - 1) & 7;
        if (sub == 0 && (PHMASK & 2)) {
            pg8::Gemm g{(const bf16_t*)(ws + WS_XN), (const bf16_t*)(ws + WS_WIN) + (size_t)l * NPROJ * DM, M, NPROJ, DM};
            pg8::StaticOrder S; S.init(M, NPROJ, G, bid);
            EpiProj E{(bf16_t*)(ws + WS_PROJ), (float*)(ws + WS_LOGF), (const float*)(ws + WS_CTL + 4096) + l * 512};
            if (NAIVE_MASK & 1) { StProj st{(bf16_t*)(ws + WS_PROJ), (float*)(ws + WS_LOGF), (const float*)(ws + WS_CTL + 4096) + l * 512};
                naive_gemm<false>((const bf16_t*)(ws + WS_XN), DM, p.in[1] + (size_t)l * DM * INW, INW, INW, 0, lds, bid, G, tid, st); }
            else pg8::gemm_phase<EpiProj, pg8::StaticOrder, true, true>(lds, g, S, E, tid);
        } else if (sub == 1 && (PHMASK & 4)) {
            for (int it = bid; it < 256 + 1024; it += G) {
                int t2 = tid; asm volatile("" : "+v"(t2));
                const int l2 = t2 & 63, w2 = __builtin_amdgcn_readfirstlane(t2 >> 6);
                if (it < 256) compress_item(p, l, it, lds, t2, w2, l2);
                else prep_item(p, l, it - 256, lds, t2, w2, l2);
            }
        } else if (sub == 2 && (PHMASK & 8)) {
            unsigned* ctr = (unsigned*)(ws + WS_CTL) + 64 * l;
            LAS int* qslot = (LAS int*)(lds + LDS_BYTES - 16);
            for (;;) {
                if (tid == 0) *qslot = (int)atomicAdd(ctr, 1u);
                __syncthreads();
                const int item = *qslot;
                __syncthreads();
                if (item >= 128 + 2048) break;
                int t2 = tid; asm volatile("" : "+v"(t2));
                const int l2 = t2 & 63, w2 = __builtin_amdgcn_readfirstlane(t2 >> 6);
                if (item < 128) { if (HG_NAIVE) hgrn_item_naive(p, l, item, lds, t2, w2, l2); else hgrn_item(p, l, item, lds, t2, w2, l2); }
                else { if (PHMASK & 256) nsa_unit(p, l, item - 128, lds, t2, w2, l2); }
            }
        } else if ((sub == 3 || sub == 6) && (PHMASK & 16)) {
            const bool ffn = (sub == 6);
            pg8::Gemm g{ffn ? (const bf16_t*)(ws + WS_PROJ) : (const bf16_t*)(ws + WS_MIX),
                        ffn ? (const bf16_t*)(ws + WS_WFFO) + (size_t)l * DM * DFF : (const bf16_t*)(ws + WS_WOUT) + (size_t)l * DM * DM, M, DM, ffn ? DFF : DM};
            pg8::StaticOrder S; S.init(M, DM, G, bid);
            EpiRes E{(l == 0 && !ffn) ? p.in[0] : (const float*)p.out, p.out};
            if (!ffn && (NAIVE_MASK & 2)) { StRes st{(l == 0) ? p.in[0] : (const float*)p.out, p.out};
                naive_gemm<false>((const bf16_t*)(ws + WS_MIX), DM, p.in[2] + (size_t)l * DM * DM, DM, DM, 0, lds, bid, G, tid, st); }
            else if (ffn && (NAIVE_MASK & 8)) { StRes st{(const float*)p.out, p.out};
                naive_gemm<false>((const bf16_t*)(ws + WS_PROJ), DFF, p.in[14] + (size_t)l * DFF * DM, DM, DM, 0, lds, bid, G, tid, st); }
            else pg8::gemm_phase<EpiRes, pg8::StaticOrder, true, true>(lds, g, S, E, tid);
        } else if (sub == 4 && (PHMASK & 32)) {
            norm_phase(p.out, p.in[16] + l * DM, (bf16_t*)(ws + WS_XN), gw, NGW, lane);
        } else if (sub == 5 && (PHMASK & 64)) {
            pg8::Gemm g{(const bf16_t*)(ws + WS_XN), (const bf16_t*)(ws + WS_WFFI) + (size_t)l * 2 * DFF * DM, M, 2 * DFF, DM};
            pg8::StaticOrder S; S.init(M, 2 * DFF, G, bid);
            EpiSwiGLU E{(bf16_t*)(ws + WS_PROJ)};
            if (NAIVE_MASK & 4) { StSwi st{(bf16_t*)(ws + WS_PROJ)};
                naive_gemm<true>((const bf16_t*)(ws + WS_XN), DM, p.in[13] + (size_t)l * DM * 2 * DFF, 2 * DFF, DFF, DFF, lds, bid, G, tid, st); }
            else pg8::gemm_phase<EpiSwiGLU, pg8::StaticOrder, true, true>(lds, g, S, E, tid);
        } else if (sub == 7) {
            if (l + 1 < DEPTH) norm_phase(p.out, p.in[15] + (l + 1) * DM, (bf16_t*)(ws + WS_XN), gw, NGW, lane);
        }
    }
}

#ifndef MK_COOP
#define MK_COOP 1
#endif
extern "C" void kernel_launch(void* const* d_in, const int* in_sizes, int n_in, void* d_out, int out_size, void* d_ws, size_t ws_size, hipStream_t stream) {
    static int grid = 0;
    if (grid == 0) {
        if (n_in != 17 || out_size != M * DM || ws_size < WS_END) { fprintf(stderr, "kernel_launch: unexpected shapes (n_in %d out %d ws %zu)\n", n_in, out_size, ws_size); grid = -1; return; }
        int dev = 0, cus = 0, per_cu = 0;
        (void)hipGetDevice(&dev); (void)hipDeviceGetAttribute(&cus, hipDeviceAttributeMultiprocessorCount, dev);
        if (hipFuncSetAttribute((const void*)fwd_kernel, hipFuncAttributeMaxDynamicSharedMemorySize, LDS_BYTES) != hipSuccess) { fprintf(stderr, "kernel_launch: hipFuncSetAttribute failed\n"); grid = -1; return; }
        if (hipOccupancyMaxActiveBlocksPerMultiprocessor(&per_cu, (const void*)fwd_kernel, NTHREADS, LDS_BYTES) != hipSuccess || per_cu < 1) { fprintf(stderr, "kernel_launch: occupancy query says %d\n", per_cu); per_cu = 1; }
        (void)hipGetLastError();
        grid = cus > 0 ? cus : 256;
    }
    if (grid < 0) return;
    Params p{};
    for (int i = 0; i < 17; ++i) p.in[i] = (const float*)d_in[i];
    p.out = (float*)d_out; p.ws = (unsigned char*)d_ws;
#if MK_COOP
    p.ph_lo = 0; p.ph_hi = N_PHASES;
    void* args[] = {&p};
    hipError_t e = hipLaunchCooperativeKernel((const void*)fwd_kernel, dim3(grid), dim3(NTHREADS), args, LDS_BYTES, stream);
    if (e != hipSuccess) fprintf(stderr, "cooperative launch failed: %s (grid %d)\n", hipGetErrorString(e), grid);
#else
    for (int ph = 0; ph < N_PHASES; ++ph) {
        p.ph_lo = ph; p.ph_hi = ph + 1;
        hipLaunchKernelGGL(fwd_kernel, dim3(grid), dim3(NTHREADS), LDS_BYTES, stream, p);
    }
#endif
}
```

Measured before the change: 6.485 ms.

## Use static softmax max bound in NSA attention and tile-major V layout

Replaces the online-softmax running max in the NSA selected, sliding and compressed branches with a fixed upper bound derived from the QK-norm gain magnitudes, so each tile skips the max reduction and rescaling. The score accumulator is seeded with the negative bound so exp2 applies directly, masking runs only on tiles that need it, and the two row tiles share V fragment loads. V-transposed storage becomes tile-major for contiguous loads with a two-deep register prefetch, NSA items are reordered by batch group, and the output accumulator moves to LDS to relieve registers. A program-table phase sequencer with probe hooks is added; the fixed bound risks underflow when actual scores sit far below it.

```diff
diff --git a/kernel.hip b/kernel.hip
--- a/kernel.hip
+++ b/kernel.hip
@@ -176,10 +176,10 @@
 constexpr int LDS_BYTES = 143360;
 constexpr int NTHREADS = 512;
 
-struct Params { const float* in[17]; float* out; unsigned char* ws; int ph_lo, ph_hi; };
+struct Params { const float* in[17]; float* out; unsigned char* ws; int ph_lo, ph_hi; unsigned char prog[48]; };
 
 __device__ __forceinline__ float bf2f(bf16_t v) { return __uint_as_float(((unsigned)v) << 16); }
-__device__ __forceinline__ unsigned pk2(float lo, float hi) { return pg8::cvt_pk_bf16(lo, hi); }
+__device__ __forceinline__ unsigned pk2(float lo, float hi) { unsigned r; asm("v_cvt_pk_bf16_f32 %0, %1, %2" : "=v"(r) : "v"(lo), "v"(hi)); return r; }
 __device__ __forceinline__ bf16_t f2bf(float f) { return (bf16_t)(pk2(f, 0.f) & 0xffffu); }
 __device__ __forceinline__ float wave_sum(float v) {
 #pragma unroll
@@ -189,6 +189,7 @@
 __device__ __forceinline__ float fast_sigmoid(float x) { return __builtin_amdgcn_rcpf(1.f + __expf(-x)); }
 __device__ __forceinline__ float fast_silu(float x) { return x * fast_sigmoid(x); }
 #define LDS_WAIT() asm volatile("s_waitcnt lgkmcnt(0)" ::: "memory")
+#define LDS_BARRIER() do { asm volatile("s_waitcnt lgkmcnt(0)" ::: "memory"); __builtin_amdgcn_s_barrier(); asm volatile("" ::: "memory"); } while (0)
 #define MFMA16(a, b, c) __builtin_amdgcn_mfma_f32_16x16x32_bf16((a), (b), (c), 0, 0, 0)
 
 struct EpiProj {
@@ -324,8 +325,8 @@
     }
     if (gw == 0) {
         unsigned* ctl = (unsigned*)(ws + WS_CTL);
-        if (lane < 2) ctl[64 * lane] = 0u;
-        float* LB = (float*)(ws + WS_CTL + 4096);
+        if (lane < 48) ctl[64 * lane] = 0u;
+        float* LB = (float*)(ws + WS_CTL + 16384);
         for (int c = lane; c < 512; c += 64) { const float l0 = p.in[3][c], l1 = p.in[3][512 + c]; LB[c] = 0.f; LB[512 + c] = 1.f / (1.f + expf(l0 - l1)); }
     }
     norm_phase(p.in[0], p.in[15], (bf16_t*)(ws + WS_XN), gw, NGW, lane);
@@ -378,7 +379,7 @@
     __syncthreads();
     {
         const int r = tid >> 1, h2 = tid & 1, typ = r >> 7, g = (r >> 6) & 1, d = r & 63;
-        bf16_t* dst = (bf16_t*)(ws + (typ ? WS_VWT : WS_VST)) + ((size_t)(b * 2 + g) * 64 + d) * T + tc * 64 + 32 * h2;
+        bf16_t* dst = (bf16_t*)(ws + (typ ? WS_VWT : WS_VST)) + (((size_t)(b * 2 + g) * 32 + tc) * 64 + d) * 64 + 32 * h2;
 #pragma unroll
         for (int q4 = 0; q4 < 4; ++q4) {
             unsigned w[4];
@@ -745,99 +746,108 @@
     __device__ __forceinline__ void operator()(int row, int col, float g, float u) const { A[(size_t)row * DFF + col] = f2bf(g / (1.f + expf(-g)) * u); } };
 
 template <int MODE>
-__device__ __forceinline__ void attn_tile(const LAS bf16_t* Ks, const LAS bf16_t* Vs, const bf16x8 (&qf)[2][2], f32x4 (&o)[2][4], float (&mrow)[2], float (&lrow)[2],
-                                          const int (&tk)[2], const unsigned (&selm)[2], int j, int quad, int r16) {
+__device__ __forceinline__ void attn_tile(const LAS bf16_t* Ks, const LAS bf16_t* Vs, const bf16x8 (&qf)[2][2], f32x4 (&o)[2][4], float (&lsum)[2], float m0,
+                                          const int (&tk)[2], const unsigned (&selm)[2], int j, int quad, int r16, int mask_kind) {
+    f32x4 s[2][4];
+    const float nm0 = -m0;
+#pragma unroll
+    for (int kt = 0; kt < 4; ++kt) {
+        s[0][kt] = (f32x4){nm0, nm0, nm0, nm0}; s[1][kt] = (f32x4){nm0, nm0, nm0, nm0};
+#pragma unroll
+        for (int kb = 0; kb < 2; ++kb) {
+            const bf16x8 a = *(const LAS bf16x8*)(Ks + (16 * kt + r16) * 72 + 32 * kb + 8 * quad);
+            s[0][kt] = MFMA16(a, qf[0][kb], s[0][kt]); s[1][kt] = MFMA16(a, qf[1][kb], s[1][kt]);
+        }
+    }
+    bf16x8 pf[2][2];
 #pragma unroll
     for (int rt = 0; rt < 2; ++rt) {
-        f32x4 s[4];
-#pragma unroll
-        for (int kt = 0; kt < 4; ++kt) {
-            s[kt] = (f32x4){0.f, 0.f, 0.f, 0.f};
-#pragma unroll
-            for (int kb = 0; kb < 2; ++kb) {
-                const bf16x8 a = *(const LAS bf16x8*)(Ks + (16 * kt + r16) * 72 + 32 * kb + 8 * quad);
-                s[kt] = MFMA16(a, qf[rt][kb], s[kt]);
-            }
-        }
+#pragma unroll
+        for (int kt = 0; kt < 4; ++kt)
+#pragma unroll
+            for (int e = 0; e < 4; ++e) s[rt][kt][e] = __builtin_amdgcn_exp2f(s[rt][kt][e]);
         const bool blk = (MODE == 1) ? (((selm[rt] >> j) & 1u) != 0u) : true;
-        const int kbase = 64 * j + 4 * quad;
-        const int hi = blk ? tk[rt] : -1;
-        const int lo = (MODE == 2) ? tk[rt] - 512 : -1;
-        float mx = -1e30f;
-#pragma unroll
-        for (int kt = 0; kt < 4; ++kt)
-#pragma unroll
-            for (int e = 0; e < 4; ++e) {
-                const int kpos = kbase + 16 * kt + e;
-                const bool v = (kpos <= hi) && (kpos > lo);
-                s[kt][e] = v ? s[kt][e] : -1e30f;
-                mx = fmaxf(mx, s[kt][e]);
-            }
-        mx = fmaxf(mx, __shfl_xor(mx, 16)); mx = fmaxf(mx, __shfl_xor(mx, 32));
-        const float mnew = fmaxf(mrow[rt], mx);
-        const float alpha = __builtin_amdgcn_exp2f(mrow[rt] - mnew);
-        mrow[rt] = mnew;
+        if (mask_kind == 2) {
+            const int kbase = 64 * j + 4 * quad;
+            const int hi = blk ? tk[rt] : -1;
+            const int lo = (MODE == 2) ? tk[rt] - 512 : -1;
+#pragma unroll
+            for (int kt = 0; kt < 4; ++kt)
+#pragma unroll
+                for (int e = 0; e < 4; ++e) {
+                    const int kpos = kbase + 16 * kt + e;
+                    const bool v = (kpos <= hi) && (kpos > lo);
+                    s[rt][kt][e] = v ? s[rt][kt][e] : 0.f;
+                }
+        }
         float rs = 0.f;
 #pragma unroll
-        for (int kt = 0; kt < 4; ++kt)
-#pragma unroll
-            for (int e = 0; e < 4; ++e) { const float pv = (s[kt][e] > -1e29f) ? __builtin_amdgcn_exp2f(s[kt][e] - mnew) : 0.f; s[kt][e] = pv; rs += pv; }
-        rs += __shfl_xor(rs, 16); rs += __shfl_xor(rs, 32);
-        lrow[rt] = lrow[rt] * alpha + rs;
-#pragma unroll
-        for (int dt = 0; dt < 4; ++dt) o[rt][dt] = o[rt][dt] * alpha;
-        bf16x8 pf[2];
+        for (int kt = 0; kt < 4; ++kt) rs += (s[rt][kt][0] + s[rt][kt][1]) + (s[rt][kt][2] + s[rt][kt][3]);
+        const unsigned keep = (mask_kind == 1 && !blk) ? 0u : 0xffffffffu;
+        if (mask_kind == 1) rs = blk ? rs : 0.f;
+        lsum[rt] += rs;
 #pragma unroll
         for (int kb2 = 0; kb2 < 2; ++kb2) {
             u32x4 w;
-            w.x = pk2(s[2 * kb2][0], s[2 * kb2][1]); w.y = pk2(s[2 * kb2][2], s[2 * kb2][3]);
-            w.z = pk2(s[2 * kb2 + 1][0], s[2 * kb2 + 1][1]); w.w = pk2(s[2 * kb2 + 1][2], s[2 * kb2 + 1][3]);
-            pf[kb2] = __builtin_bit_cast(bf16x8, w);
-        }
-#pragma unroll
-        for (int dt = 0; dt < 4; ++dt)
-#pragma unroll
-            for (int kb2 = 0; kb2 < 2; ++kb2) {
-                const u32x2 v0 = *(const LAS u32x2*)(Vs + (16 * dt + r16) * 136 + 32 * kb2 + 4 * quad);
-                const u32x2 v1 = *(const LAS u32x2*)(Vs + (16 * dt + r16) * 136 + 32 * kb2 + 16 + 4 * quad);
-                const bf16x8 vf = __builtin_bit_cast(bf16x8, ((u32x4){v0.x, v0.y, v1.x, v1.y}));
-                o[rt][dt] = MFMA16(vf, pf[kb2], o[rt][dt]);
-            }
-    }
+            w.x = pk2(s[rt][2 * kb2][0], s[rt][2 * kb2][1]); w.y = pk2(s[rt][2 * kb2][2], s[rt][2 * kb2][3]);
+            w.z = pk2(s[rt][2 * kb2 + 1][0], s[rt][2 * kb2 + 1][1]); w.w = pk2(s[rt][2 * kb2 + 1][2], s[rt][2 * kb2 + 1][3]);
+            if (mask_kind == 1) { w.x &= keep; w.y &= keep; w.z &= keep; w.w &= keep; }
+            pf[rt][kb2] = __builtin_bit_cast(bf16x8, w);
+        }
+    }
+#pragma unroll
+    for (int dt = 0; dt < 4; ++dt)
+#pragma unroll
+        for (int kb2 = 0; kb2 < 2; ++kb2) {
+            const u32x2 v0 = *(const LAS u32x2*)(Vs + (16 * dt + r16) * 136 + 32 * kb2 + 4 * quad);
+            const u32x2 v1 = *(const LAS u32x2*)(Vs + (16 * dt + r16) * 136 + 32 * kb2 + 16 + 4 * quad);
+            const bf16x8 vf = __builtin_bit_cast(bf16x8, ((u32x4){v0.x, v0.y, v1.x, v1.y}));
+            o[0][dt] = MFMA16(vf, pf[0][kb2], o[0][dt]); o[1][dt] = MFMA16(vf, pf[1][kb2], o[1][dt]);
+        }
 }
 
 template <int MODE>
-__device__ __forceinline__ void attn_branch(const bf16_t* Kb, const bf16_t* VTb, LAS bf16_t* Ks, LAS bf16_t* Vs, const bf16x8 (&qf)[2][2], f32x4 (&out)[2][4],
-                                            const float (&gsc)[2], const int (&tk)[2], const unsigned (&selm)[2], unsigned uni, int jlo, int jhi, int tid, int quad, int r16) {
+__device__ __forceinline__ void attn_branch(const bf16_t* Kb, const bf16_t* VTb, LAS bf16_t* Ks, LAS bf16_t* Vs, const bf16x8 (&qf)[2][2], LAS f32x4* outs,
+                                            const float (&gsc)[2], const int (&tk)[2], const unsigned (&selm)[2], unsigned uni, bool sel_varies, int jlo, int jhi, int tid, int quad, int r16, float m0) {
     f32x4 o[2][4];
 #pragma unroll
     for (int rt = 0; rt < 2; ++rt)
 #pragma unroll
         for (int dt = 0; dt < 4; ++dt) o[rt][dt] = (f32x4){0.f, 0.f, 0.f, 0.f};
-    float mrow[2] = {-1e30f, -1e30f}, lrow[2] = {0.f, 0.f};
+    float lsum[2] = {0.f, 0.f};
     const int lr = tid >> 3, lc = (tid & 7) * 8;
-    int j = jlo; while (j <= jhi && !((uni >> j) & 1u)) ++j;
-    u32x4 kreg = (u32x4){0u, 0u, 0u, 0u}, vreg = (u32x4){0u, 0u, 0u, 0u};
-    if (j <= jhi) { kreg = *(const u32x4*)(Kb + (size_t)(64 * j + lr) * 64 + lc); vreg = *(const u32x4*)(VTb + (size_t)lr * T + 64 * j + lc); }
-    while (j <= jhi) {
-        __syncthreads();
-        *(LAS u32x4*)(Ks + lr * 72 + lc) = kreg; *(LAS u32x4*)(Vs + lr * 136 + lc) = vreg;
-        int jn = j + 1; while (jn <= jhi && !((uni >> jn) & 1u)) ++jn;
-        if (jn <= jhi) { kreg = *(const u32x4*)(Kb + (size_t)(64 * jn + lr) * 64 + lc); vreg = *(const u32x4*)(VTb + (size_t)lr * T + 64 * jn + lc); }
-        __syncthreads();
-        attn_tile<MODE>(Ks, Vs, qf, o, mrow, lrow, tk, selm, j, quad, r16);
-        j = jn;
-    }
+#define NSA_NEXT(jv) do { ++(jv); } while ((jv) <= jhi && !((uni >> (jv)) & 1u))
+#define NSA_LOAD(kr, vr, jv) do { kr = *(const u32x4*)(Kb + (size_t)(64 * (jv) + lr) * 64 + lc); vr = *(const u32x4*)(VTb + (size_t)(64 * (jv) + lr) * 64 + lc); } while (0)
+#define NSA_STEP(kr, vr, jcur, jload) do { LDS_BARRIER(); *(LAS u32x4*)(Ks + lr * 72 + lc) = kr; *(LAS u32x4*)(Vs + lr * 136 + lc) = vr; \
+        if ((jload) <= jhi) NSA_LOAD(kr, vr, jload); LDS_BARRIER(); \
+        attn_tile<MODE>(Ks, Vs, qf, o, lsum, m0, tk, selm, jcur, quad, r16, (((jcur) == jhi) || (MODE == 2 && (jcur) + 8 <= jhi)) ? 2 : ((MODE == 1 && sel_varies) ? 1 : 0)); } while (0)
+    int j0 = jlo - 1; NSA_NEXT(j0);
+    int j1 = j0; NSA_NEXT(j1);
+    u32x4 kA = (u32x4){0u, 0u, 0u, 0u}, vA = kA, kB = kA, vB = kA;
+    if (j0 <= jhi) NSA_LOAD(kA, vA, j0);
+    if (j1 <= jhi) NSA_LOAD(kB, vB, j1);
+    while (j0 <= jhi) {
+        int j2 = j1; NSA_NEXT(j2);
+        NSA_STEP(kA, vA, j0, j2);
+        if (j1 > jhi) break;
+        int j3 = j2; NSA_NEXT(j3);
+        NSA_STEP(kB, vB, j1, j3);
+        j0 = j2; j1 = j3;
+    }
+#undef NSA_NEXT
+#undef NSA_LOAD
+#undef NSA_STEP
 #pragma unroll
     for (int rt = 0; rt < 2; ++rt) {
-        const float inv = lrow[rt] > 0.f ? gsc[rt] / lrow[rt] : 0.f;
-#pragma unroll
-        for (int dt = 0; dt < 4; ++dt) out[rt][dt] = out[rt][dt] + o[rt][dt] * inv;
+        float lr_ = lsum[rt]; lr_ += __shfl_xor(lr_, 16); lr_ += __shfl_xor(lr_, 32);
+        const float inv = lr_ > 0.f ? gsc[rt] / lr_ : 0.f;
+#pragma unroll
+        for (int dt = 0; dt < 4; ++dt) outs[(rt * 4 + dt) * 64] = outs[(rt * 4 + dt) * 64] + o[rt][dt] * inv;
     }
 }
 
 __device__ __forceinline__ void nsa_unit(const Params& p, int l, int item, LAS unsigned char* lds, int tid, int wave, int lane) {
-    const int qt = 31 - (item >> 6), bg = item & 63, b = bg >> 1, g = bg & 1, t0 = qt * 64;
+    const int qt = 31 - (item & 31), bg = item >> 5, b = bg >> 1, g = bg & 1, t0 = qt * 64;
     const int quad = lane >> 4, r16 = lane & 15, hh = lane & 3;
     unsigned char* ws = p.ws;
     const bf16_t* PROJ = (const bf16_t*)(ws + WS_PROJ);
@@ -859,6 +869,14 @@
     for (int rt = 0; rt < 2; ++rt)
 #pragma unroll
         for (int br = 0; br < 3; ++br) { const float z = bf2f(PROJ[(size_t)(b * T + tk[rt]) * NPROJ + C_GT + (g * 4 + hh) * 3 + br]); gt[br][rt] = 1.f / (1.f + __expf(-z)); }
+    float m0c, m0s, m0w;
+    {
+        const float* qg = p.in[5] + l * 64; const float* kg = p.in[6] + l * 192;
+        float gq = fabsf(qg[lane]), g0 = fabsf(kg[lane]), g1 = fabsf(kg[64 + lane]), g2 = fabsf(kg[128 + lane]);
+#pragma unroll
+        for (int ofs = 1; ofs < 64; ofs <<= 1) { gq = fmaxf(gq, __shfl_xor(gq, ofs)); g0 = fmaxf(g0, __shfl_xor(g0, ofs)); g1 = fmaxf(g1, __shfl_xor(g1, ofs)); g2 = fmaxf(g2, __shfl_xor(g2, ofs)); }
+        m0c = 64.f * QSCALE * gq * g0 * 1.001f; m0s = 64.f * QSCALE * gq * g1 * 1.001f; m0w = 64.f * QSCALE * gq * g2 * 1.001f;
+    }
     f32x4 out[2][4];
 #pragma unroll
     for (int rt = 0; rt < 2; ++rt)
@@ -883,17 +901,11 @@
 #pragma unroll
                 for (int kb = 0; kb < 2; ++kb) { const bf16x8 a = *(const LAS bf16x8*)(Ks + (16 * kt + r16) * 72 + 32 * kb + 8 * quad); s[kt] = MFMA16(a, qf[rt][kb], s[kt]); }
             }
-            float mx = -1e30f;
+            float rs = 0.f;
 #pragma unroll
             for (int kt = 0; kt < 8; ++kt)
 #pragma unroll
-                for (int e = 0; e < 4; ++e) { const int n = 16 * kt + 4 * quad + e; const bool v = (16 * n + 31 <= tk[rt]); mx = fmaxf(mx, v ? s[kt][e] : -1e30f); }
-            mx = fmaxf(mx, __shfl_xor(mx, 16)); mx = fmaxf(mx, __shfl_xor(mx, 32));
-            float rs = 0.f;
-#pragma unroll
-            for (int kt = 0; kt < 8; ++kt)
-#pragma unroll
-                for (int e = 0; e < 4; ++e) { const int n = 16 * kt + 4 * quad + e; const bool v = (16 * n + 31 <= tk[rt]); const float pv = v ? exp2f(s[kt][e] - mx) : 0.f; s[kt][e] = pv; rs += pv; }
+                for (int e = 0; e < 4; ++e) { const int n = 16 * kt + 4 * quad + e; const bool v = (16 * n + 31 <= tk[rt]); const float pv = v ? __builtin_amdgcn_exp2f(s[kt][e] - m0c) : 0.f; s[kt][e] = pv; rs += pv; }
             rs += __shfl_xor(rs, 16); rs += __shfl_xor(rs, 32);
             const float inv = rs > 0.f ? 1.f / rs : 0.f;
 #pragma unroll
@@ -930,6 +942,11 @@
             asm volatile("" ::: "memory");
         }
     }
+    LAS f32x4* outs = (LAS f32x4*)(lds + 49152) + wave * 512 + lane;
+#pragma unroll
+    for (int rt = 0; rt < 2; ++rt)
+#pragma unroll
+        for (int dt = 0; dt < 4; ++dt) outs[(rt * 4 + dt) * 64] = out[rt][dt];
     unsigned selm[2], uni;
     if (qt >= 16) {
         __syncthreads();
@@ -951,11 +968,11 @@
     } else { selm[0] = selm[1] = uni = (2u << qt) - 1u; }
     {
         const float gsc[2] = {gt[1][0], gt[1][1]};
-        attn_branch<1>((const bf16_t*)(ws + WS_KS) + (size_t)bg * T * 64, (const bf16_t*)(ws + WS_VST) + (size_t)bg * 64 * T, Ks, Vs, qf, out, gsc, tk, selm, uni, 0, qt, tid, quad, r16);
+        attn_branch<1>((const bf16_t*)(ws + WS_KS) + (size_t)bg * T * 64, (const bf16_t*)(ws + WS_VST) + (size_t)bg * 64 * T, Ks, Vs, qf, outs, gsc, tk, selm, uni, qt >= 16, 0, qt, tid, quad, r16, m0s);
     }
     {
         const float gsc[2] = {gt[2][0], gt[2][1]};
-        attn_branch<2>((const bf16_t*)(ws + WS_KW) + (size_t)bg * T * 64, (const bf16_t*)(ws + WS_VWT) + (size_t)bg * 64 * T, Ks, Vs, qf, out, gsc, tk, selm, 0xffffffffu, qt > 8 ? qt - 8 : 0, qt, tid, quad, r16);
+        attn_branch<2>((const bf16_t*)(ws + WS_KW) + (size_t)bg * T * 64, (const bf16_t*)(ws + WS_VWT) + (size_t)bg * 64 * T, Ks, Vs, qf, outs, gsc, tk, selm, 0xffffffffu, false, qt > 8 ? qt - 8 : 0, qt, tid, quad, r16, m0w);
     }
     {
         bf16_t* MIX = (bf16_t*)(ws + WS_MIX);
@@ -963,7 +980,8 @@
         for (int rt = 0; rt < 2; ++rt)
 #pragma unroll
             for (int dt = 0; dt < 4; ++dt) {
-                u32x2 w; w.x = pk2(out[rt][dt][0], out[rt][dt][1]); w.y = pk2(out[rt][dt][2], out[rt][dt][3]);
+                const f32x4 ov = outs[(rt * 4 + dt) * 64];
+                u32x2 w; w.x = pk2(ov[0], ov[1]); w.y = pk2(ov[2], ov[3]);
                 if (NSA_ZERO) { w.x = 0u; w.y = 0u; }
                 *(u32x2*)(MIX + (size_t)(b * T + tk[rt]) * DM + 512 + (g * 4 + hh) * 64 + 16 * dt + 4 * quad) = w;
             }
@@ -971,6 +989,15 @@
     __syncthreads();
 }
 
+#ifndef PROBE_NSA2
+#define PROBE_NSA2 0
+#endif
+#ifndef PROBE_HG2
+#define PROBE_HG2 0
+#endif
+#ifndef PROBE_DUP
+#define PROBE_DUP 0
+#endif
 #ifndef NAIVE_MASK
 #define NAIVE_MASK 0
 #endif
@@ -995,16 +1022,16 @@
             asm volatile("s_waitcnt vmcnt(0)" ::: "memory");
             __syncthreads();
         }
+        const int code = p.prog[ph], l = code >> 4, sub = code & 15;
         int tid = threadIdx.x; asm volatile("" : "+v"(tid));
         int bid = blockIdx.x; asm volatile("" : "+s"(bid));
         const int lane = tid & 63, wave = __builtin_amdgcn_readfirstlane(tid >> 6), gw = bid * 8 + wave;
-        if (ph == 0) { if (PHMASK & 1) prologue_phase(p, lds, gw, NGW, wave, lane); continue; }
-        const int l = (ph - 1) >> 3, sub = (ph - 1) & 7;
+        if (sub == 8) { prologue_phase(p, lds, gw, NGW, wave, lane); continue; }
         if (sub == 0 && (PHMASK & 2)) {
             pg8::Gemm g{(const bf16_t*)(ws + WS_XN), (const bf16_t*)(ws + WS_WIN) + (size_t)l * NPROJ * DM, M, NPROJ, DM};
             pg8::StaticOrder S; S.init(M, NPROJ, G, bid);
-            EpiProj E{(bf16_t*)(ws + WS_PROJ), (float*)(ws + WS_LOGF), (const float*)(ws + WS_CTL + 4096) + l * 512};
-            if (NAIVE_MASK & 1) { StProj st{(bf16_t*)(ws + WS_PROJ), (float*)(ws + WS_LOGF), (const float*)(ws + WS_CTL + 4096) + l * 512};
+            EpiProj E{(bf16_t*)(ws + WS_PROJ), (float*)(ws + WS_LOGF), (const float*)(ws + WS_CTL + 16384) + l * 512};
+            if (NAIVE_MASK & 1) { StProj st{(bf16_t*)(ws + WS_PROJ), (float*)(ws + WS_LOGF), (const float*)(ws + WS_CTL + 16384) + l * 512};
                 naive_gemm<false>((const bf16_t*)(ws + WS_XN), DM, p.in[1] + (size_t)l * DM * INW, INW, INW, 0, lds, bid, G, tid, st); }
             else pg8::gemm_phase<EpiProj, pg8::StaticOrder, true, true>(lds, g, S, E, tid);
         } else if (sub == 1 && (PHMASK & 4)) {
@@ -1014,19 +1041,21 @@
                 if (it < 256) compress_item(p, l, it, lds, t2, w2, l2);
                 else prep_item(p, l, it - 256, lds, t2, w2, l2);
             }
-        } else if (sub == 2 && (PHMASK & 8)) {
-            unsigned* ctr = (unsigned*)(ws + WS_CTL) + 64 * l;
+        } else if ((sub == 2 || sub == 9) && (PHMASK & 8)) {
+            unsigned* ctr = (unsigned*)(ws + WS_CTL) + 64 * ph;
             LAS int* qslot = (LAS int*)(lds + LDS_BYTES - 16);
             for (;;) {
-                if (tid == 0) *qslot = (int)atomicAdd(ctr, 1u);
+                if (tid == 0) *qslot = (int)atomicAdd(ctr, 1u) + (sub == 9 ? 128 : 0);
                 __syncthreads();
                 const int item = *qslot;
                 __syncthreads();
                 if (item >= 128 + 2048) break;
                 int t2 = tid; asm volatile("" : "+v"(t2));
                 const int l2 = t2 & 63, w2 = __builtin_amdgcn_readfirstlane(t2 >> 6);
-                if (item < 128) { if (HG_NAIVE) hgrn_item_naive(p, l, item, lds, t2, w2, l2); else hgrn_item(p, l, item, lds, t2, w2, l2); }
-                else { if (PHMASK & 256) nsa_unit(p, l, item - 128, lds, t2, w2, l2); }
+                if (item < 128) { if (HG_NAIVE) hgrn_item_naive(p, l, item, lds, t2, w2, l2); else hgrn_item(p, l, item, lds, t2, w2, l2);
+                    if (PROBE_HG2) { int t3 = t2; asm volatile("" : "+v"(t3)); hgrn_item(p, l, item, lds, t3, __builtin_amdgcn_readfirstlane(t3 >> 6), t3 & 63); } }
+                else { nsa_unit(p, l, item - 128, lds, t2, w2, l2);
+                }
             }
         } else if ((sub == 3 || sub == 6) && (PHMASK & 16)) {
             const bool ffn = (sub == 6);
@@ -1072,13 +1101,18 @@
     Params p{};
     for (int i = 0; i < 17; ++i) p.in[i] = (const float*)d_in[i];
     p.out = (float*)d_out; p.ws = (unsigned char*)d_ws;
+    int np = 0;
+    auto add = [&](int l, int sub, int dupbit) { p.prog[np++] = (unsigned char)((l << 4) | sub); if (PROBE_DUP & dupbit) p.prog[np++] = (unsigned char)((l << 4) | sub); };
+    add(0, 8, 1);
+    for (int l = 0; l < DEPTH; ++l) { add(l, 0, 0); add(l, 1, 2); add(l, 2, 4); if (PROBE_NSA2) add(l, 9, 0); add(l, 3, 0); add(l, 4, 1); add(l, 5, 0); add(l, 6, 0); if (l + 1 < DEPTH) add(l, 7, 1); }
+    const int N_PH = np;
 #if MK_COOP
-    p.ph_lo = 0; p.ph_hi = N_PHASES;
+    p.ph_lo = 0; p.ph_hi = N_PH;
     void* args[] = {&p};
     hipError_t e = hipLaunchCooperativeKernel((const void*)fwd_kernel, dim3(grid), dim3(NTHREADS), args, LDS_BYTES, stream);
     if (e != hipSuccess) fprintf(stderr, "cooperative launch failed: %s (grid %d)\n", hipGetErrorString(e), grid);
 #else
-    for (int ph = 0; ph < N_PHASES; ++ph) {
+    for (int ph = 0; ph < N_PH; ++ph) {
         p.ph_lo = ph; p.ph_hi = ph + 1;
         hipLaunchKernelGGL(fwd_kernel, dim3(grid), dim3(NTHREADS), LDS_BYTES, stream, p);
     }
```

After: 6.165 ms. 1.05x faster.
